# Optimization experiments

Measured on AMD Instinct MI355X. Metric: run time of the kernel, lower is better.

The kernel has to match this reference:

```python
"""Hybrid bidirectional encoder trunk (DEPTH layers) applied to two request batches with shared weights.

Each layer: pre-RMSNorm -> ONE combined input projection whose columns are partitioned among
  A) bidirectional gated linear attention (GLA, chunked, low-rank data-dependent decay, one scan per direction),
  B) chunked spatial-gating MLP (gMLP SGU, 128-position chunks, per-group 128x128 position mixing),
  C) windowed grouped-query attention (|i-j| <= 128) with learned per-head sink logit, QK-norm and partial rotary,
each branch multiplied by its own SiLU gate path, projected to D_MODEL (row blocks of w_br), merged with
per-channel sigmoid gates computed from the normalised input, then ONE output projection and a residual add.

Inputs:  x_prompt (BATCH, SEQ, D_MODEL), x_sample (DEC_BATCH, DEC_SEQ, D_MODEL), weights stacked over DEPTH.
Outputs: (y_prompt (BATCH, SEQ, D_MODEL), y_sample (DEC_BATCH, DEC_SEQ, D_MODEL)).
"""
import jax, jax.numpy as jnp
from jax import lax
import numpy as np

D_MODEL = 4096
BATCH = 8
SEQ = 2048
DEPTH = 2
DEC_BATCH = 1
DEC_SEQ = 16384

HEAD_DIM = 128
GLA_WIDTH = 3 * D_MODEL // 8
GLA_DV = 2 * HEAD_DIM
GLA_HEADS = GLA_WIDTH // GLA_DV
GLA_DK = HEAD_DIM
GLA_QK_WIDTH = GLA_HEADS * GLA_DK
GLA_CHUNK = 64
GLA_GATE_RANK = 16
GLA_GATE_TAU = 16.0
SGU_WIDTH = D_MODEL // 4
SGU_CHUNK = 128
SGU_GROUP_DIM = 128
SGU_GROUPS = SGU_WIDTH // SGU_GROUP_DIM
ATT_WIDTH = 3 * D_MODEL // 8
ATT_Q_HEADS = ATT_WIDTH // HEAD_DIM
ATT_KV_HEADS = 4
ATT_GROUP = ATT_Q_HEADS // ATT_KV_HEADS
ATT_KV_WIDTH = ATT_KV_HEADS * HEAD_DIM
WINDOW = 128
ROPE_THETA = 500000.0
ROPE_DIMS = HEAD_DIM // 4
N_BRANCH = 3
MIX_WIDTH = GLA_WIDTH + SGU_WIDTH + ATT_WIDTH
SPLIT_SIZES = (GLA_QK_WIDTH, GLA_QK_WIDTH, GLA_WIDTH, 2 * GLA_GATE_RANK, GLA_WIDTH,
               SGU_WIDTH, SGU_WIDTH, SGU_WIDTH,
               ATT_WIDTH, ATT_KV_WIDTH, ATT_KV_WIDTH, ATT_WIDTH,
               N_BRANCH * D_MODEL)
N_IN = sum(SPLIT_SIZES)
NORM_EPS = 1e-6
LN_EPS = 1e-5


def _rms_norm(x, gain):
    xf = x.astype(jnp.float32)
    y = xf * lax.rsqrt(jnp.mean(xf * xf, axis=-1, keepdims=True) + NORM_EPS)
    return (y * gain.astype(jnp.float32)).astype(x.dtype)


def _layer_norm(x, gain, bias):
    xf = x.astype(jnp.float32)
    mu = jnp.mean(xf, axis=-1, keepdims=True)
    xc = xf - mu
    y = xc * lax.rsqrt(jnp.mean(xc * xc, axis=-1, keepdims=True) + LN_EPS)
    return (y * gain.astype(jnp.float32) + bias.astype(jnp.float32)).astype(x.dtype)


def _partial_rope(x):
    S = x.shape[1]
    inv_freq = ROPE_THETA ** (-jnp.arange(0, ROPE_DIMS, 2, dtype=jnp.float32) / ROPE_DIMS)
    ang = jnp.arange(S, dtype=jnp.float32)[:, None] * inv_freq[None, :]
    cos = jnp.cos(ang)[None, :, None, :]
    sin = jnp.sin(ang)[None, :, None, :]
    xf = x.astype(jnp.float32)
    half = ROPE_DIMS // 2
    x1 = xf[..., :half]
    x2 = xf[..., half:ROPE_DIMS]
    out = jnp.concatenate([x1 * cos - x2 * sin, x2 * cos + x1 * sin, xf[..., ROPE_DIMS:]], axis=-1)
    return out.astype(x.dtype)


def _gla_chunked(q, k, v, log_a):
    B, S, H, DK = q.shape
    DV = v.shape[-1]
    C = GLA_CHUNK
    NC = S // C

    def to_chunks(t):
        return t.astype(jnp.float32).reshape(B, NC, C, H, t.shape[-1]).transpose(1, 0, 3, 2, 4)

    qc = to_chunks(q) * (DK ** -0.5)
    kc = to_chunks(k)
    vc = to_chunks(v)
    gc = to_chunks(log_a)
    lower = jnp.tril(jnp.ones((C, C), dtype=bool))

    def step(state, inp):
        qi, ki, vi, gi = inp
        b = jnp.cumsum(gi, axis=2)
        b_last = b[:, :, -1:, :]
        o_inter = jnp.einsum('bhtd,bhde->bhte', qi * jnp.exp(b), state)
        diff = b[:, :, :, None, :] - b[:, :, None, :, :]
        decay = jnp.exp(jnp.where(lower[:, :, None], diff, -jnp.inf))
        scores = jnp.einsum('bhtsd,bhsd->bhts', qi[:, :, :, None, :] * decay, ki)
        o_intra = jnp.einsum('bhts,bhse->bhte', scores, vi)
        new_state = (jnp.exp(b_last[:, :, 0, :, None]) * state
                     + jnp.einsum('bhsd,bhse->bhde', ki * jnp.exp(b_last - b), vi))
        return new_state, o_inter + o_intra

    state0 = jnp.zeros((B, H, DK, DV), jnp.float32)
    _, o = lax.scan(step, state0, (qc, kc, vc, gc))
    return o.transpose(1, 0, 3, 2, 4).reshape(B, S, H, DV)


def _window_attention(q, k, v, sink):
    B, S = q.shape[:2]
    nb = S // WINDOW
    qb = q.reshape(B, nb, WINDOW, ATT_KV_HEADS, ATT_GROUP, HEAD_DIM)
    pad = ((0, 0), (WINDOW, WINDOW), (0, 0), (0, 0))
    kp = jnp.pad(k, pad).reshape(B, nb + 2, WINDOW, ATT_KV_HEADS, HEAD_DIM)
    vp = jnp.pad(v, pad).reshape(B, nb + 2, WINDOW, ATT_KV_HEADS, HEAD_DIM)
    kb = jnp.concatenate([kp[:, :-2], kp[:, 1:-1], kp[:, 2:]], axis=2)
    vb = jnp.concatenate([vp[:, :-2], vp[:, 1:-1], vp[:, 2:]], axis=2)
    s = jnp.einsum('bnqhgd,bnkhd->bnhgqk', qb, kb,
                   preferred_element_type=jnp.float32) * (HEAD_DIM ** -0.5)
    blk = jnp.arange(nb)[:, None, None]
    qpos = blk * WINDOW + jnp.arange(WINDOW)[None, :, None]
    kpos = blk * WINDOW - WINDOW + jnp.arange(3 * WINDOW)[None, None, :]
    valid = (jnp.abs(kpos - qpos) <= WINDOW) & (kpos >= 0) & (kpos < S)
    s = jnp.where(valid[None, :, None, None], s, -jnp.inf)
    sink_logit = jnp.broadcast_to(
        sink.astype(jnp.float32).reshape(1, 1, ATT_KV_HEADS, ATT_GROUP, 1, 1), s.shape[:-1] + (1,))
    p = jax.nn.softmax(jnp.concatenate([s, sink_logit], axis=-1), axis=-1)[..., :-1]
    o = jnp.einsum('bnhgqk,bnkhd->bnqhgd', p.astype(v.dtype), vb)
    return o.reshape(B, S, ATT_Q_HEADS * HEAD_DIM)


def _layer(x, norm_gain, w_in, gla_gate_up, gla_gate_bias, gla_norm_gain,
           sgu_ln_gain, sgu_ln_bias, sgu_w, sgu_b, q_norm_gain, k_norm_gain, sink,
           gate_bias, w_br, w_out):
    B, S, _ = x.shape
    h = _rms_norm(x, norm_gain) @ w_in
    split_idx = [int(i) for i in np.cumsum(SPLIT_SIZES)[:-1]]
    (a_q, a_k, a_v, a_lr, a_gate, b_u, b_v, b_gate,
     c_q, c_k, c_v, c_gate, g_merge) = jnp.split(h, split_idx, axis=-1)

    qa = a_q.reshape(B, S, GLA_HEADS, GLA_DK)
    ka = a_k.reshape(B, S, GLA_HEADS, GLA_DK)
    va = a_v.reshape(B, S, GLA_HEADS, GLA_DV)
    lr = a_lr.reshape(B, S, 2, GLA_GATE_RANK)
    z = jnp.einsum('bsjr,jrk->bsjk', lr, gla_gate_up) + gla_gate_bias
    log_a = (jax.nn.log_sigmoid(z.astype(jnp.float32)) / GLA_GATE_TAU).reshape(B, S, 2, GLA_HEADS, GLA_DK)
    fwd = _gla_chunked(qa, ka, va, log_a[:, :, 0])
    rev = lambda t: jnp.flip(t, axis=1)
    bwd = rev(_gla_chunked(rev(qa), rev(ka), rev(va), rev(log_a[:, :, 1])))
    o_a = _rms_norm(fwd + bwd, gla_norm_gain).astype(x.dtype).reshape(B, S, GLA_WIDTH) * jax.nn.silu(a_gate)

    u = jax.nn.gelu(b_u)
    vv = _layer_norm(jax.nn.gelu(b_v), sgu_ln_gain, sgu_ln_bias)
    vr = vv.reshape(B, S // SGU_CHUNK, SGU_CHUNK, SGU_GROUPS, SGU_GROUP_DIM)
    mixed = jnp.einsum('gpq,bnqgc->bnpgc', sgu_w, vr) + sgu_b.T[None, None, :, :, None]
    o_b = u * mixed.reshape(B, S, SGU_WIDTH) * jax.nn.silu(b_gate)

    qc = _partial_rope(_rms_norm(c_q.reshape(B, S, ATT_Q_HEADS, HEAD_DIM), q_norm_gain))
    kc = _partial_rope(_rms_norm(c_k.reshape(B, S, ATT_KV_HEADS, HEAD_DIM), k_norm_gain))
    vc = c_v.reshape(B, S, ATT_KV_HEADS, HEAD_DIM)
    o_c = _window_attention(qc, kc, vc, sink) * jax.nn.silu(c_gate)

    gates = jax.nn.sigmoid(g_merge.reshape(B, S, N_BRANCH, D_MODEL) + gate_bias)
    y_a = o_a @ w_br[:GLA_WIDTH]
    y_b = o_b @ w_br[GLA_WIDTH:GLA_WIDTH + SGU_WIDTH]
    y_c = o_c @ w_br[GLA_WIDTH + SGU_WIDTH:]
    merged = gates[:, :, 0] * y_a + gates[:, :, 1] * y_b + gates[:, :, 2] * y_c
    return x + merged @ w_out


def setup_inputs(seed: int = 0) -> dict:
    key = jax.random.key(seed)
    ks = jax.random.split(key, 17)
    nrm = jax.random.normal
    f32 = jnp.float32
    return {
        "x_prompt": nrm(ks[0], (BATCH, SEQ, D_MODEL), f32),
        "x_sample": nrm(ks[1], (DEC_BATCH, DEC_SEQ, D_MODEL), f32),
        "norm_gain": 1.0 + 0.02 * nrm(ks[2], (DEPTH, D_MODEL), f32),
        "w_in": nrm(ks[3], (DEPTH, D_MODEL, N_IN), f32) * (D_MODEL ** -0.5),
        "gla_gate_up": nrm(ks[4], (DEPTH, 2, GLA_GATE_RANK, GLA_QK_WIDTH), f32) * (GLA_GATE_RANK ** -0.5),
        "gla_gate_bias": 0.1 * nrm(ks[5], (DEPTH, 2, GLA_QK_WIDTH), f32),
        "gla_norm_gain": 1.0 + 0.02 * nrm(ks[6], (DEPTH, GLA_DV), f32),
        "sgu_ln_gain": 1.0 + 0.02 * nrm(ks[7], (DEPTH, SGU_WIDTH), f32),
        "sgu_ln_bias": 0.02 * nrm(ks[8], (DEPTH, SGU_WIDTH), f32),
        "sgu_w": nrm(ks[9], (DEPTH, SGU_GROUPS, SGU_CHUNK, SGU_CHUNK), f32) * (SGU_CHUNK ** -0.5),
        "sgu_b": 1.0 + 0.02 * nrm(ks[10], (DEPTH, SGU_GROUPS, SGU_CHUNK), f32),
        "q_norm_gain": 1.0 + 0.02 * nrm(ks[11], (DEPTH, HEAD_DIM), f32),
        "k_norm_gain": 1.0 + 0.02 * nrm(ks[12], (DEPTH, HEAD_DIM), f32),
        "sink": 0.5 * nrm(ks[13], (DEPTH, ATT_Q_HEADS), f32),
        "gate_bias": 0.1 * nrm(ks[14], (DEPTH, N_BRANCH, D_MODEL), f32),
        "w_br": nrm(ks[15], (DEPTH, MIX_WIDTH, D_MODEL), f32) * (MIX_WIDTH ** -0.5),
        "w_out": nrm(ks[16], (DEPTH, D_MODEL, D_MODEL), f32) * (D_MODEL ** -0.5),
    }


def reference(x_prompt, x_sample, norm_gain, w_in, gla_gate_up, gla_gate_bias, gla_norm_gain,
              sgu_ln_gain, sgu_ln_bias, sgu_w, sgu_b, q_norm_gain, k_norm_gain, sink,
              gate_bias, w_br, w_out):
    y_prompt = x_prompt
    y_sample = x_sample
    for l in range(DEPTH):
        params = (norm_gain[l], w_in[l], gla_gate_up[l], gla_gate_bias[l], gla_norm_gain[l],
                  sgu_ln_gain[l], sgu_ln_bias[l], sgu_w[l], sgu_b[l], q_norm_gain[l],
                  k_norm_gain[l], sink[l], gate_bias[l], w_br[l], w_out[l])
        y_prompt = _layer(y_prompt, *params)
        y_sample = _layer(y_sample, *params)
    return (y_prompt, y_sample)
```

## Files before the change

kernel.hip:

```cpp
#include <hip/hip_runtime.h>
#include <cstdio>
#include <cstdint>

#ifndef MFMA_SGU
#define MFMA_SGU 1
#endif
#ifndef MFMA_ATT
#define MFMA_ATT 1
#endif
#ifndef MFMA_GLA
#define MFMA_GLA 1
#endif
#ifndef MK_N_LAUNCHES
#define MK_N_LAUNCHES 1
#endif

namespace pg8 {
#define PG8_LAS __attribute__((address_space(3)))
typedef unsigned short bf16_t;
typedef short bf16x8 __attribute__((ext_vector_type(8)));
typedef float f32x4 __attribute__((ext_vector_type(4)));
typedef unsigned u32x4 __attribute__((ext_vector_type(4)));
constexpr int BM = 256, BK = 64, HALF = 128, HTB = HALF * BK * 2, STAGE_BYTES = 8 * HTB, NXCD = 8, WGM = 8;

__host__ __device__ __forceinline__ int lds_byte(int r, int c) { const int st = (r >> 4) * 2 + (c >> 5), rr = r & 15, cc = c & 31, ob = rr * 64 + cc * 2; return st * 1024 + (ob ^ (((ob >> 9) & 1) << 5)); }
__host__ __device__ __forceinline__ void stage_rc(int b, int& R, int& C) { const int st = b / 1024, sb = b % 1024, swz = sb ^ (((sb >> 9) & 1) << 5); R = (st >> 1) * 16 + swz / 64; C = (st & 1) * 32 + (swz % 64) / 2; }
__host__ __device__ __forceinline__ int perm32(int rho) { const int n = rho >> 4, i = rho & 15; return 8 * (i >> 2) + 4 * n + (i & 3); }

struct Unit { int pm, pn, k0, nt, tag; };
struct Gemm { const bf16_t* A; const bf16_t* Bt; int lda, ldb; };

__host__ __device__ __forceinline__ void static_tile(int L, int nM, int nN, int& pm, int& pn) {
    const int nwg = nM * nN; int wgid = L;
    { const int q = nwg / NXCD, r = nwg % NXCD, xcd = wgid % NXCD, off = wgid / NXCD; wgid = (xcd < r ? xcd * (q + 1) : r * (q + 1) + (xcd - r) * q) + off; }
    const int nig = WGM * nN, gid = wgid / nig, fm = gid * WGM, gsz = (nM - fm) < WGM ? (nM - fm) : WGM;
    pm = fm + ((wgid % nig) % gsz); pn = (wgid % nig) / gsz;
}

__device__ __forceinline__ unsigned cvt_pk_bf16(float lo, float hi) { unsigned r; asm volatile("v_cvt_pk_bf16_f32 %0, %1, %2" : "=v"(r) : "v"(lo), "v"(hi)); return r; }

template <class Epi, class Sched, bool ALIGN_EPI, bool SP2>
__device__ __forceinline__ void gemm_phase(PG8_LAS unsigned char* lds, const Gemm g, const Sched& S, const Epi& E) {
    const int tid = threadIdx.x, wid = __builtin_amdgcn_readfirstlane(tid >> 6), lane = tid & 63, wr = wid >> 2, wc = wid & 3, fr = lane & 15, fq = lane >> 4;
    unsigned voffA[2], voffB[2];
#pragma unroll
    for (int i = 0; i < 2; ++i) { int R, C; stage_rc(tid * 16 + i * 8192, R, C); const int Rb = Epi::PERM ? ((R & ~31) + perm32(R & 31)) : R;
        voffA[i] = (unsigned)(R * g.lda + C) * 2u; voffB[i] = (unsigned)(Rb * g.ldb + C) * 2u; }
    const size_t kstep = (size_t)(BK * 2);
    const size_t hstepA = (size_t)HALF * g.lda * 2, hstepB = (size_t)HALF * g.ldb * 2;
    const unsigned ldsw = (unsigned)wid * 1024u;
    const int aoff = lds_byte(wr * 64 + fr, fq * 8), boff = lds_byte(wc * 32 + fr, fq * 8);
#define PG8_SA(b, h) (((b) * 2 + (h)) * HTB)
#define PG8_SB(b, h) ((4 + (b) * 2 + (h)) * HTB)
#define PG8_STAGE(bufoff, gbase, voff) do { _Pragma("unroll") for (int _i = 0; _i < 2; ++_i) \
        __builtin_amdgcn_global_load_lds((const unsigned*)((const char*)(gbase) + (voff)[_i]), (PG8_LAS unsigned*)(lds + (bufoff) + ldsw + _i * 8192), 16, 0, 0); } while (0)
#define PG8_LDA(dst, b, h) do { _Pragma("unroll") for (int m = 0; m < 4; ++m) _Pragma("unroll") for (int k = 0; k < 2; ++k) dst[m][k] = *(const PG8_LAS bf16x8*)(lds + PG8_SA(b, h) + aoff + m * 2048 + k * 1024); } while (0)
#define PG8_LDB(dst, b, h) do { _Pragma("unroll") for (int n = 0; n < 2; ++n) _Pragma("unroll") for (int k = 0; k < 2; ++k) dst[n][k] = *(const PG8_LAS bf16x8*)(lds + PG8_SB(b, h) + boff + n * 2048 + k * 1024); } while (0)
#define PG8_MMA(ai, bj, At, Bt) do { __builtin_amdgcn_s_setprio(1); _Pragma("unroll") for (int m = 0; m < 4; ++m) _Pragma("unroll") for (int n = 0; n < 2; ++n) _Pragma("unroll") for (int k = 0; k < 2; ++k) \
        acc[ai][bj][m][n] = __builtin_amdgcn_mfma_f32_16x16x32_bf16(Bt[n][k], At[m][k], acc[ai][bj][m][n], 0, 0, 0); __builtin_amdgcn_s_setprio(0); } while (0)
#define PG8_WAIT_V(n) asm volatile("s_waitcnt vmcnt(" #n ")" ::: "memory")
#define PG8_WAIT_L(n) asm volatile("s_waitcnt lgkmcnt(" #n ")" ::: "memory")
#define PG8_BAR __builtin_amdgcn_s_barrier()
#define PG8_SCHED __builtin_amdgcn_sched_barrier(0)
    Unit cur, nxt; int ui = 0;
    if (!S.next(0, cur)) return;
    f32x4 acc[2][2][4][2];
#pragma unroll
    for (int a = 0; a < 2; ++a)
#pragma unroll
        for (int b = 0; b < 2; ++b)
#pragma unroll
            for (int m = 0; m < 4; ++m)
#pragma unroll
                for (int n = 0; n < 2; ++n) acc[a][b][m][n] = (f32x4){0.f, 0.f, 0.f, 0.f};
    bf16x8 At[4][2], B0[2][2], B1[2][2];
    const char* cA = (const char*)g.A + ((size_t)cur.pm * BM * g.lda + cur.k0) * 2; const char* cB = (const char*)g.Bt + ((size_t)cur.pn * BM * g.ldb + cur.k0) * 2;
    if constexpr (SP2) {
        PG8_STAGE(PG8_SB(0, 0), cB, voffB); PG8_STAGE(PG8_SB(0, 1), cB + hstepB, voffB); PG8_STAGE(PG8_SA(0, 0), cA, voffA); PG8_STAGE(PG8_SA(0, 1), cA + hstepA, voffA);
        if (wr == 1) PG8_BAR;
        PG8_WAIT_V(2); PG8_BAR;
        PG8_STAGE(PG8_SB(1, 0), cB + kstep, voffB); PG8_STAGE(PG8_SA(1, 0), cA + kstep, voffA); PG8_STAGE(PG8_SB(1, 1), cB + hstepB + kstep, voffB);
        PG8_WAIT_V(6); PG8_BAR;
    } else {
        PG8_STAGE(PG8_SB(0, 0), cB, voffB); PG8_STAGE(PG8_SA(0, 0), cA, voffA); PG8_STAGE(PG8_SB(0, 1), cB + hstepB, voffB); PG8_STAGE(PG8_SA(0, 1), cA + hstepA, voffA);
        if (wr == 1) PG8_BAR;
        PG8_WAIT_V(4); PG8_BAR;
        PG8_STAGE(PG8_SB(1, 0), cB + kstep, voffB); PG8_STAGE(PG8_SA(1, 0), cA + kstep, voffA); PG8_STAGE(PG8_SB(1, 1), cB + hstepB + kstep, voffB);
        PG8_WAIT_V(6); PG8_BAR;
    }
    for (;;) {
        const bool has_next = S.next(ui + 1, nxt);
        const char* nA = has_next ? (const char*)g.A + ((size_t)nxt.pm * BM * g.lda + nxt.k0) * 2 : cA; const char* nB = has_next ? (const char*)g.Bt + ((size_t)nxt.pn * BM * g.ldb + nxt.k0) * 2 : cB;
        const int nt = cur.nt;
        for (int t = 0; t < nt; t += 2) {
            const bool last = (t == nt - 2);
            const char* a1 = cA + (size_t)(t + 1) * kstep;
            const char* a2 = last ? nA : cA + (size_t)(t + 2) * kstep; const char* b2 = last ? nB : cB + (size_t)(t + 2) * kstep;
            const char* a3 = a2 + kstep; const char* b3 = b2 + kstep;
            if constexpr (SP2) {
            PG8_LDB(B0, 0, 0); PG8_LDB(B1, 0, 1); PG8_SCHED; PG8_LDA(At, 0, 0); PG8_STAGE(PG8_SA(1, 1), a1 + hstepA, voffA);
            PG8_WAIT_V(8); PG8_WAIT_L(0); PG8_BAR; PG8_MMA(0, 0, At, B0); PG8_MMA(0, 1, At, B1); PG8_BAR; PG8_SCHED;
            PG8_LDA(At, 0, 1); PG8_STAGE(PG8_SB(0, 0), b2, voffB); PG8_STAGE(PG8_SB(0, 1), b2 + hstepB, voffB); PG8_STAGE(PG8_SA(0, 0), a2, voffA);
            PG8_WAIT_V(8); PG8_WAIT_L(0); PG8_BAR; PG8_MMA(1, 0, At, B0); PG8_MMA(1, 1, At, B1); PG8_BAR; PG8_SCHED;
            PG8_LDB(B0, 1, 0); PG8_LDB(B1, 1, 1); PG8_SCHED; PG8_LDA(At, 1, 0); PG8_STAGE(PG8_SA(0, 1), a2 + hstepA, voffA);
            PG8_WAIT_V(8); PG8_WAIT_L(0); PG8_BAR; PG8_MMA(0, 0, At, B0); PG8_MMA(0, 1, At, B1); PG8_BAR; PG8_SCHED;
            PG8_LDA(At, 1, 1); PG8_STAGE(PG8_SB(1, 0), b3, voffB); PG8_STAGE(PG8_SB(1, 1), b3 + hstepB, voffB); PG8_STAGE(PG8_SA(1, 0), a3, voffA);
            PG8_WAIT_V(8); PG8_WAIT_L(0); PG8_BAR; PG8_MMA(1, 0, At, B0); PG8_MMA(1, 1, At, B1); PG8_BAR; PG8_SCHED;
            } else {
            PG8_LDB(B0, 0, 0); PG8_SCHED; PG8_LDA(At, 0, 0); PG8_STAGE(PG8_SA(1, 1), a1 + hstepA, voffA);
            PG8_WAIT_L(8); PG8_BAR; PG8_WAIT_L(0); PG8_MMA(0, 0, At, B0); PG8_BAR; PG8_SCHED;
            PG8_LDB(B1, 0, 1); PG8_STAGE(PG8_SB(0, 0), b2, voffB);
            PG8_BAR; PG8_WAIT_L(0); PG8_MMA(0, 1, At, B1); PG8_BAR;
            PG8_LDA(At, 0, 1); PG8_STAGE(PG8_SA(0, 0), a2, voffA);
            PG8_BAR; PG8_WAIT_L(0); PG8_MMA(1, 0, At, B0); PG8_BAR; PG8_SCHED;
            PG8_STAGE(PG8_SB(0, 1), b2 + hstepB, voffB);
            PG8_WAIT_V(6); PG8_BAR; PG8_MMA(1, 1, At, B1); PG8_BAR;
            PG8_LDB(B0, 1, 0); PG8_SCHED; PG8_LDA(At, 1, 0); PG8_STAGE(PG8_SA(0, 1), a2 + hstepA, voffA);
            PG8_WAIT_L(8); PG8_BAR; PG8_WAIT_L(0); PG8_MMA(0, 0, At, B0); PG8_BAR; PG8_SCHED;
            PG8_LDB(B1, 1, 1); PG8_STAGE(PG8_SB(1, 0), b3, voffB);
            PG8_BAR; PG8_WAIT_L(0); PG8_MMA(0, 1, At, B1); PG8_BAR;
            PG8_LDA(At, 1, 1); PG8_STAGE(PG8_SA(1, 0), a3, voffA);
            PG8_BAR; PG8_WAIT_L(0); PG8_MMA(1, 0, At, B0); PG8_BAR; PG8_SCHED;
            PG8_STAGE(PG8_SB(1, 1), b3 + hstepB, voffB);
            PG8_WAIT_V(6); PG8_BAR; PG8_MMA(1, 1, At, B1); PG8_BAR;
            }
        }
        if constexpr (ALIGN_EPI) { if (wr == 0) PG8_BAR; }
        E(acc, cur, wr, wc, fr, fq);
        if (!has_next) break;
#pragma unroll
        for (int a = 0; a < 2; ++a)
#pragma unroll
            for (int b = 0; b < 2; ++b)
#pragma unroll
                for (int m = 0; m < 4; ++m)
#pragma unroll
                    for (int n = 0; n < 2; ++n) acc[a][b][m][n] = (f32x4){0.f, 0.f, 0.f, 0.f};
        cur = nxt; cA = nA; cB = nB; ++ui;
        if constexpr (ALIGN_EPI) { if (wr == 1) PG8_BAR; }
    }
    PG8_WAIT_V(0);
    if constexpr (!ALIGN_EPI) { if (wr == 0) PG8_BAR; }
    PG8_BAR;
#undef PG8_SA
#undef PG8_SB
#undef PG8_STAGE
#undef PG8_LDA
#undef PG8_LDB
#undef PG8_MMA
#undef PG8_WAIT_V
#undef PG8_WAIT_L
#undef PG8_BAR
#undef PG8_SCHED
}
}

constexpr int NWAVES = 8;
constexpr int T = 32768, TP = 16384;
constexpr int D = 4096, NIN = 24096, DEPTH = 2;
constexpr int HP = 24064;
constexpr int NBROWS = 24320;
constexpr int C_AQ = 0, C_AK = 768, C_AV = 1536, C_AG = 3072, C_BU = 4608, C_BV = 5632, C_BG = 6656, C_CQ = 7680, C_CK = 9216, C_CV = 9728, C_CG = 10240, C_GM = 11776, C_LR = 24064;
constexpr int O_A = 0, O_B = 1536, O_C = 2560;
constexpr int N_PHASES = 17;
constexpr int N_LAUNCHES = MK_N_LAUNCHES;

constexpr size_t MiB = 1u << 20;
constexpr size_t WS_CTL = 0, CTL_ZERO_BYTES = 1 * MiB;
constexpr size_t WS_ROPE = 1 * MiB;
constexpr size_t WS_WIN = 3 * MiB, WIN_BYTES = (size_t)NBROWS * D * 2;
constexpr size_t WS_WBR = WS_WIN + 2 * 190 * MiB, WSQ_BYTES = (size_t)D * D * 2;
constexpr size_t WS_WOUT = WS_WBR + 64 * MiB;
constexpr size_t WS_XN = WS_WOUT + 64 * MiB;
constexpr size_t WS_H = WS_XN + 256 * MiB;
constexpr size_t WS_ST = WS_H + 1504 * MiB;
constexpr size_t WS_MG = WS_ST + 384 * MiB;
constexpr size_t WS_LR = WS_MG + 256 * MiB;
constexpr size_t WS_DECC = WS_LR + 8 * MiB;
constexpr size_t WS_END = WS_DECC + 4 * MiB;
static_assert(WIN_BYTES <= 190 * MiB && (size_t)T * HP * 2 <= 1504 * MiB, "ws map");
constexpr int CW_TMO = 0, CW_CODE = 1;
constexpr int CW_BAR = 4096;

constexpr int RING_OFF = 0, RING_BYTES = 131072;
constexpr int LDSCTL_OFF = RING_BYTES, MISC_OFF = LDSCTL_OFF + 320;
constexpr int LDS_BYTES = 147456;

#define GAS __attribute__((address_space(1)))
#define LAS __attribute__((address_space(3)))
typedef unsigned short bf16;
typedef unsigned v4u __attribute__((ext_vector_type(4)));
typedef unsigned v2u __attribute__((ext_vector_type(2)));
typedef float f32x4 __attribute__((ext_vector_type(4)));
typedef GAS unsigned gu32;
#define RLX_AGENT __ATOMIC_RELAXED, __HIP_MEMORY_SCOPE_AGENT
#define LDS_WAIT() asm volatile("s_waitcnt lgkmcnt(0)" ::: "memory")
#define VM_WAIT() asm volatile("s_waitcnt vmcnt(0)" ::: "memory")
__device__ __forceinline__ unsigned f2bf(float f) { unsigned u = __builtin_bit_cast(unsigned, f); return (u + 0x7fffu + ((u >> 16) & 1u)) >> 16; }
__device__ __forceinline__ unsigned pk2(float lo, float hi) { return f2bf(lo) | (f2bf(hi) << 16); }
__device__ __forceinline__ float bflo(unsigned w) { return __uint_as_float(w << 16); }
__device__ __forceinline__ float bfhi(unsigned w) { return __uint_as_float(w & 0xffff0000u); }
__device__ __forceinline__ float bf1(bf16 v) { return __uint_as_float((unsigned)v << 16); }
__device__ __forceinline__ float sigm(float x) { return __builtin_amdgcn_rcpf(1.0f + __builtin_amdgcn_exp2f(-1.44269504089f * x)); }

#define XB_TMO      128
#define XB_XCNT(j)  (256  + 64 * (j))
#define XB_XSUB(j)  (1280 + 64 * (j))
#define XB_XGEN(j)  (2304 + 64 * (j))
#define XB_TOP      3328
#define XB_TOPGEN   3392
#define XCD_BAR_WORDS 3456
#define XB_SPIN_CAP (1u << 24)
__device__ __forceinline__ unsigned xb_ld(unsigned* p)              { return __hip_atomic_load(p, __ATOMIC_RELAXED, __HIP_MEMORY_SCOPE_AGENT); }
__device__ __forceinline__ unsigned xb_add(unsigned* p, unsigned v) { return __hip_atomic_fetch_add(p, v, __ATOMIC_RELAXED, __HIP_MEMORY_SCOPE_AGENT); }
__device__ __forceinline__ unsigned xb_xcc_id() { return (unsigned)__builtin_amdgcn_s_getreg((3 << 11) | 20) & 0xFu; }
#define XB_SPIN(cond, bar) do { unsigned _sp = 0; while (cond) { __builtin_amdgcn_s_sleep(1); \
    if ((++_sp & 255u) == 0u) { if (xb_ld(&(bar)[XB_TMO])) break; if (_sp > XB_SPIN_CAP) { atomicAdd(&(bar)[XB_TMO], 1u); break; } } } } while (0)
struct XcdBarrier { unsigned* bar; unsigned x; volatile LAS unsigned* st; };
__device__ __forceinline__ XcdBarrier xcd_barrier_post(unsigned* bar, volatile LAS unsigned* st) {
    XcdBarrier b; b.bar = bar; b.x = xb_xcc_id(); b.st = st;
    if (threadIdx.x == 0) (void)xb_add(&bar[XB_XCNT(b.x)], 1u);
    return b;
}
__device__ __forceinline__ void xcd_barrier_complete(unsigned* bar, unsigned x, unsigned& nloc, unsigned& nx) {
    const unsigned G = gridDim.x * gridDim.y * gridDim.z;
    unsigned sum, cnt, mine, sp = 0u;
    for (;;) {
        sum = 0u; cnt = 0u; mine = 0u;
#pragma unroll
        for (unsigned j = 0; j < 16; ++j) { const unsigned c = xb_ld(&bar[XB_XCNT(j)]); sum += c; cnt += (c > 0u) ? 1u : 0u; mine = (j == x) ? c : mine; }
        if (sum == G) break;
        __builtin_amdgcn_s_sleep(1);
        if ((++sp & 255u) == 0u) { if (xb_ld(&bar[XB_TMO])) break; if (sp > XB_SPIN_CAP) { atomicAdd(&bar[XB_TMO], 1u); break; } }
    }
    nloc = mine > 0u ? mine : 1u; nx = cnt > 0u ? cnt : 1u;
}
__device__ __forceinline__ void xcd_barrier(const XcdBarrier& b) {
    asm volatile("s_waitcnt vmcnt(0)" ::: "memory");
    __syncthreads();
    if (threadIdx.x == 0) {
        unsigned* bar = b.bar;
        __builtin_amdgcn_s_waitcnt(0);
        unsigned nloc = b.st[0], nx = b.st[1];
        if (nloc == 0u) { xcd_barrier_complete(bar, b.x, nloc, nx); b.st[0] = nloc; b.st[1] = nx; }
        const unsigned old = xb_add(&bar[XB_XSUB(b.x)], 1u);
        const unsigned gen = old / nloc;
        if (old + 1u == (gen + 1u) * nloc) {
            __builtin_amdgcn_fence(__ATOMIC_RELEASE, "agent");
            asm volatile("s_waitcnt vmcnt(0)" ::: "memory");
            const unsigned og = xb_add(&bar[XB_TOP], 1u);
            const unsigned tg = og / nx;
            if (og + 1u == (tg + 1u) * nx) xb_add(&bar[XB_TOPGEN], 1u);
            else XB_SPIN(xb_ld(&bar[XB_TOPGEN]) == tg, bar);
            __builtin_amdgcn_fence(__ATOMIC_ACQUIRE, "agent");
            xb_add(&bar[XB_XGEN(b.x)], 1u);
            asm volatile("s_waitcnt vmcnt(0)" ::: "memory");
        } else {
            XB_SPIN(xb_ld(&bar[XB_XGEN(b.x)]) == gen, bar);
            __builtin_amdgcn_fence(__ATOMIC_ACQUIRE, "agent");
            asm volatile("s_waitcnt vmcnt(0)" ::: "memory");
        }
    }
    __syncthreads();
}

struct Args { const float* in[17]; float* out; unsigned char* ws; int ph_lo, ph_hi; };
struct Frame {
    LAS unsigned char* lds;
    int vcu, G;
};
#define PHASE_IDS() int tid_ = threadIdx.x; asm volatile("" : "+v"(tid_)); const int tid = tid_, lane = tid & 63, wave = __builtin_amdgcn_readfirstlane(tid >> 6); (void)tid; (void)lane; (void)wave
__device__ __forceinline__ float wave_sum(float v) {
#pragma unroll
    for (int o = 1; o < 64; o <<= 1) v += __shfl_xor(v, o);
    return v;
}
__device__ __forceinline__ float wave_max(float v) {
#pragma unroll
    for (int o = 1; o < 64; o <<= 1) v = fmaxf(v, __shfl_xor(v, o));
    return v;
}

__device__ __forceinline__ void transpose_item(const float* W, int Nsrc, int nsrc0, const float* kgain, bf16* WT, int K, int ndst0, int k0, LAS float* scr, int lane) {
#pragma unroll 8
    for (int i = 0; i < 32; ++i) { const int kk = 2 * i + (lane >> 5); float v = 0.f;
        if (nsrc0 >= 0) { v = W[(size_t)(k0 + kk) * Nsrc + nsrc0 + (lane & 31)]; if (kgain) v *= kgain[k0 + kk]; }
        scr[kk * 33 + (lane & 31)] = v; }
    LDS_WAIT(); asm volatile("" ::: "memory");
    const int c = lane & 7;
#pragma unroll
    for (int j = 0; j < 4; ++j) { const int n = (lane >> 3) + 8 * j; const LAS float* s = scr + (8 * c) * 33 + n;
        v4u o; o.x = pk2(s[0 * 33], s[1 * 33]); o.y = pk2(s[2 * 33], s[3 * 33]); o.z = pk2(s[4 * 33], s[5 * 33]); o.w = pk2(s[6 * 33], s[7 * 33]);
        *(GAS v4u*)(WT + (size_t)(ndst0 + n) * K + k0 + 8 * c) = o; }
    LDS_WAIT(); asm volatile("" ::: "memory");
}
__device__ __forceinline__ void phase_convert(Frame& F, const Args& a) {
    PHASE_IDS();
    LAS float* scr = (LAS float*)(F.lds + RING_OFF + wave * 16384);
    const int gw = F.vcu * NWAVES + wave, NGW = F.G * NWAVES;
    constexpr int I_IN = 64 * (NBROWS / 32), I_SQ = 64 * (D / 32), I_L = I_IN + 2 * I_SQ;
    for (int it = gw; it < DEPTH * I_L; it += NGW) {
        const int l = it / I_L; int r = it - l * I_L;
        if (r < I_IN) { const int nb = r % (NBROWS / 32), kb = r / (NBROWS / 32); const int nm = nb * 32;
            const int ns = nm < 3072 ? nm : (nm < C_LR ? nm + 32 : (nm < C_LR + 32 ? 3072 + (nm - C_LR) : -1));
            transpose_item(a.in[3] + (size_t)l * D * NIN, NIN, ns, a.in[2] + l * D, (bf16*)(a.ws + WS_WIN + l * (190 * MiB)), D, nm, kb * 64, scr, lane); continue; }
        r -= I_IN;
        if (r < I_SQ) { const int nb = r % (D / 32), kb = r / (D / 32);
            transpose_item(a.in[15] + (size_t)l * D * D, D, nb * 32, nullptr, (bf16*)(a.ws + WS_WBR + l * (32 * MiB)), D, nb * 32, kb * 64, scr, lane); continue; }
        r -= I_SQ;
        { const int nb = r % (D / 32), kb = r / (D / 32);
            transpose_item(a.in[16] + (size_t)l * D * D, D, nb * 32, nullptr, (bf16*)(a.ws + WS_WOUT + l * (32 * MiB)), D, nb * 32, kb * 64, scr, lane); }
    }
    float2* rt = (float2*)(a.ws + WS_ROPE);
    for (int e = (F.vcu * NWAVES + wave) * 64 + lane; e < 16384 * 16; e += F.G * NWAVES * 64) {
        const int pos = e >> 4, i = e & 15;
        const float inv = (float)pow(500000.0, -(double)(2 * i) / 32.0);
        const float ang = (float)pos * inv;
        double s, c; sincos((double)ang, &s, &c);
        rt[e] = make_float2((float)c, (float)s);
    }
}

__device__ __forceinline__ void phase_rmsnorm(Frame& F, const Args& a, int layer) {
    PHASE_IDS();
    const int gw = F.vcu * NWAVES + wave, NGW = F.G * NWAVES;
    bf16* XN = (bf16*)(a.ws + WS_XN);
    for (int m = gw; m < T; m += NGW) {
        const float* xrow = layer == 0 ? (m < TP ? a.in[0] + (size_t)m * D : a.in[1] + (size_t)(m - TP) * D) : a.out + (size_t)m * D;
        const GAS f32x4* xr = (const GAS f32x4*)xrow + lane;
        f32x4 v[16]; float s = 0.f;
#pragma unroll
        for (int j = 0; j < 16; ++j) { v[j] = xr[64 * j]; s += (v[j].x * v[j].x + v[j].y * v[j].y) + (v[j].z * v[j].z + v[j].w * v[j].w); }
        const float rstd = 1.0f / sqrtf(wave_sum(s) * (1.f / D) + 1e-6f);
        GAS v2u* o8 = (GAS v2u*)(XN + (size_t)m * D) + lane;
#pragma unroll
        for (int j = 0; j < 16; ++j) { v2u w; w.x = pk2(v[j].x * rstd, v[j].y * rstd); w.y = pk2(v[j].z * rstd, v[j].w * rstd); o8[64 * j] = w; }
    }
}

struct Sched1 {
    int c, G;
    __device__ __forceinline__ bool next(int i, pg8::Unit& u) const {
        long L = (long)i * G + c;
        if (L < 128 * 94) { pg8::static_tile((int)L, 128, 94, u.pm, u.pn); u.k0 = 0; u.nt = 64; u.tag = 0; return true; }
        L -= 128 * 94;
        if (L < 256) { u.pm = (int)(L >> 1); u.pn = 94; u.k0 = (int)(L & 1) * 2048; u.nt = 32; u.tag = (int)(L & 1); return true; }
        return false;
    }
};
struct Sched2 {
    int c, G;
    __device__ __forceinline__ bool next(int i, pg8::Unit& u) const {
        const int j = i / 3, seg = i - 3 * j; const long L = (long)j * G + c;
        if (L >= 128 * 16) return false;
        pg8::static_tile((int)L, 128, 16, u.pm, u.pn); u.tag = seg;
        u.k0 = seg == 0 ? 0 : (seg == 1 ? 1536 : 2560); u.nt = seg == 1 ? 16 : 24; return true;
    }
};
struct Sched3 {
    int c, G;
    __device__ __forceinline__ bool next(int i, pg8::Unit& u) const {
        const long L = (long)i * G + c; if (L >= 128 * 16) return false;
        pg8::static_tile((int)L, 128, 16, u.pm, u.pn); u.k0 = 0; u.nt = 64; u.tag = 0; return true;
    }
};
struct Epi1 {
    static constexpr bool PERM = true;
    bf16* H; float* LR; const float* gbias;
    __device__ __forceinline__ void operator()(const f32x4 (&acc)[2][2][4][2], const pg8::Unit& u, int wr, int wc, int fr, int fq) const {
        using namespace pg8;
        const int row0 = u.pm * BM + wr * 64 + fr;
        if (u.pn == 94) {
            if (wc == 0) { float* base = LR + (size_t)u.tag * T * 32 + 8 * fq;
#pragma unroll
                for (int ai = 0; ai < 2; ++ai)
#pragma unroll
                    for (int m = 0; m < 4; ++m) { float* rp = base + (size_t)(row0 + ai * HALF + m * 16) * 32;
                        *(f32x4*)rp = acc[ai][0][m][0]; *(f32x4*)(rp + 4) = acc[ai][0][m][1]; } }
            return;
        }
        const int pn = u.pn;
        const int act = pn < 12 ? 0 : (pn < 18 ? 1 : (pn < 26 ? 2 : (pn < 30 ? 1 : (pn < 40 ? 0 : (pn < 46 ? 1 : 3)))));
        const int col0 = pn * BM + wc * 32 + 8 * fq;
        if (act == 0) {
#pragma unroll
            for (int ai = 0; ai < 2; ++ai)
#pragma unroll
                for (int m = 0; m < 4; ++m) { bf16* rowp = H + (size_t)(row0 + ai * HALF + m * 16) * HP + col0;
#pragma unroll
                    for (int bj = 0; bj < 2; ++bj) { const f32x4 v0 = acc[ai][bj][m][0], v1 = acc[ai][bj][m][1];
                        u32x4 w; w.x = cvt_pk_bf16(v0[0], v0[1]); w.y = cvt_pk_bf16(v0[2], v0[3]); w.z = cvt_pk_bf16(v1[0], v1[1]); w.w = cvt_pk_bf16(v1[2], v1[3]);
                        *(u32x4*)(rowp + bj * HALF) = w; } }
            return;
        }
        f32x4 bv[2][2];
#pragma unroll
        for (int bj = 0; bj < 2; ++bj)
#pragma unroll
            for (int n = 0; n < 2; ++n) bv[bj][n] = act == 3 ? *(const f32x4*)(gbias + (pn - 46) * BM + wc * 32 + 8 * fq + bj * HALF + 4 * n) : (f32x4){0.f, 0.f, 0.f, 0.f};
#pragma unroll
        for (int ai = 0; ai < 2; ++ai)
#pragma unroll
            for (int m = 0; m < 4; ++m) { bf16* rowp = H + (size_t)(row0 + ai * HALF + m * 16) * HP + col0;
#pragma unroll
                for (int bj = 0; bj < 2; ++bj) { float x[8];
#pragma unroll
                    for (int j = 0; j < 4; ++j) { x[j] = acc[ai][bj][m][0][j] + bv[bj][0][j]; x[4 + j] = acc[ai][bj][m][1][j] + bv[bj][1][j]; }
#pragma unroll
                    for (int j = 0; j < 8; ++j) { const float xx = x[j];
                        const float arg = act == 2 ? 1.5957691216f * (xx + 0.044715f * xx * xx * xx) : xx;
                        const float s = sigm(arg);
                        x[j] = act == 3 ? s : xx * s; }
                    u32x4 w; w.x = cvt_pk_bf16(x[0], x[1]); w.y = cvt_pk_bf16(x[2], x[3]); w.z = cvt_pk_bf16(x[4], x[5]); w.w = cvt_pk_bf16(x[6], x[7]);
                    *(u32x4*)(rowp + bj * HALF) = w; } }
    }
};
struct Epi2 {
    static constexpr bool PERM = true;
    const bf16* H; bf16* MG;
    __device__ __forceinline__ void operator()(const f32x4 (&acc)[2][2][4][2], const pg8::Unit& u, int wr, int wc, int fr, int fq) const {
        using namespace pg8;
        const int row0 = u.pm * BM + wr * 64 + fr, col0 = u.pn * BM + wc * 32 + 8 * fq, seg = u.tag;
#pragma unroll
        for (int ai = 0; ai < 2; ++ai)
#pragma unroll
            for (int m = 0; m < 4; ++m) { const size_t row = (size_t)(row0 + ai * HALF + m * 16);
                const bf16* gp = H + row * HP + C_GM + seg * D + col0; bf16* mp = MG + row * D + col0;
#pragma unroll
                for (int bj = 0; bj < 2; ++bj) { const u32x4 gw = *(const u32x4*)(gp + bj * HALF);
                    float x[8];
#pragma unroll
                    for (int j = 0; j < 4; ++j) { x[j] = acc[ai][bj][m][0][j]; x[4 + j] = acc[ai][bj][m][1][j]; }
                    x[0] *= bflo(gw.x); x[1] *= bfhi(gw.x); x[2] *= bflo(gw.y); x[3] *= bfhi(gw.y); x[4] *= bflo(gw.z); x[5] *= bfhi(gw.z); x[6] *= bflo(gw.w); x[7] *= bfhi(gw.w);
                    if (seg > 0) { const u32x4 pw = *(const u32x4*)(mp + bj * HALF);
                        x[0] += bflo(pw.x); x[1] += bfhi(pw.x); x[2] += bflo(pw.y); x[3] += bfhi(pw.y); x[4] += bflo(pw.z); x[5] += bfhi(pw.z); x[6] += bflo(pw.w); x[7] += bfhi(pw.w); }
                    u32x4 w; w.x = cvt_pk_bf16(x[0], x[1]); w.y = cvt_pk_bf16(x[2], x[3]); w.z = cvt_pk_bf16(x[4], x[5]); w.w = cvt_pk_bf16(x[6], x[7]);
                    *(u32x4*)(mp + bj * HALF) = w; } }
    }
};
struct Epi3 {
    static constexpr bool PERM = false;
    const float* xp; const float* xs; float* out; int layer;
    __device__ __forceinline__ void operator()(const f32x4 (&acc)[2][2][4][2], const pg8::Unit& u, int wr, int wc, int fr, int fq) const {
        using namespace pg8;
        const int row0 = u.pm * BM + wr * 64 + fr, col0 = u.pn * BM + wc * 32 + 4 * fq;
#pragma unroll
        for (int ai = 0; ai < 2; ++ai)
#pragma unroll
            for (int m = 0; m < 4; ++m) { const int row = row0 + ai * HALF + m * 16;
                const float* xr = (layer == 0 ? (row < TP ? xp + (size_t)row * D : xs + (size_t)(row - TP) * D) : out + (size_t)row * D) + col0;
                float* op = out + (size_t)row * D + col0;
#pragma unroll
                for (int bj = 0; bj < 2; ++bj)
#pragma unroll
                    for (int n = 0; n < 2; ++n) { const f32x4 xv = *(const f32x4*)(xr + bj * HALF + n * 16); *(f32x4*)(op + bj * HALF + n * 16) = xv + acc[ai][bj][m][n]; } }
    }
};

__device__ __forceinline__ void phase_prep(Frame& F, const Args& a, int layer) {
    PHASE_IDS();
    const int gw = F.vcu * NWAVES + wave, NGW = F.G * NWAVES;
    bf16* H = (bf16*)(a.ws + WS_H);
    const float2* rt = (const float2*)(a.ws + WS_ROPE);
    const float* qg = a.in[11] + layer * 128; const float* kg = a.in[12] + layer * 128;
    for (int it = gw; it < T * 16; it += NGW) {
        const int row = it >> 4, h = it & 15; const bool isq = h < 12;
        unsigned* p = (unsigned*)(H + (size_t)row * HP + (isq ? C_CQ + h * 128 : C_CK + (h - 12) * 128)) + lane;
        const unsigned w = *p; float x0 = bflo(w), x1 = bfhi(w);
        const float rstd = 1.0f / sqrtf(wave_sum(x0 * x0 + x1 * x1) * (1.f / 128.f) + 1e-6f);
        const float* gn = isq ? qg : kg;
        x0 = x0 * rstd * gn[2 * lane]; x1 = x1 * rstd * gn[2 * lane + 1];
        const int pos = row < TP ? (row & 2047) : row - TP;
        const float p0 = __shfl_xor(x0, 8), p1 = __shfl_xor(x1, 8);
        if (lane < 16) { const int fi = 2 * (lane & 7); const float2 c0 = rt[pos * 16 + fi], c1 = rt[pos * 16 + fi + 1];
            if (lane < 8) { x0 = x0 * c0.x - p0 * c0.y; x1 = x1 * c1.x - p1 * c1.y; }
            else          { x0 = x0 * c0.x + p0 * c0.y; x1 = x1 * c1.x + p1 * c1.y; } }
        if (isq) { x0 *= 0.08838834764831845f; x1 *= 0.08838834764831845f; }
        *p = pk2(x0, x1);
    }
#if !MFMA_SGU
    const float* lg = a.in[7] + layer * 1024; const float* lb = a.in[8] + layer * 1024;
    for (int row = gw; row < T; row += NGW) {
        v4u* p = (v4u*)(H + (size_t)row * HP + C_BV) + lane;
        v4u w0 = p[0], w1 = p[64]; float x[16];
        x[0] = bflo(w0.x); x[1] = bfhi(w0.x); x[2] = bflo(w0.y); x[3] = bfhi(w0.y); x[4] = bflo(w0.z); x[5] = bfhi(w0.z); x[6] = bflo(w0.w); x[7] = bfhi(w0.w);
        x[8] = bflo(w1.x); x[9] = bfhi(w1.x); x[10] = bflo(w1.y); x[11] = bfhi(w1.y); x[12] = bflo(w1.z); x[13] = bfhi(w1.z); x[14] = bflo(w1.w); x[15] = bfhi(w1.w);
        float s = 0.f;
#pragma unroll
        for (int j = 0; j < 16; ++j) s += x[j];
        const float mean = wave_sum(s) * (1.f / 1024.f); float q = 0.f;
#pragma unroll
        for (int j = 0; j < 16; ++j) { x[j] -= mean; q += x[j] * x[j]; }
        const float rstd = 1.0f / sqrtf(wave_sum(q) * (1.f / 1024.f) + 1e-5f);
#pragma unroll
        for (int j = 0; j < 16; ++j) { const int c = (j < 8 ? 8 * lane + j : 512 + 8 * lane + (j - 8)); x[j] = x[j] * rstd * lg[c] + lb[c]; }
        w0.x = pk2(x[0], x[1]); w0.y = pk2(x[2], x[3]); w0.z = pk2(x[4], x[5]); w0.w = pk2(x[6], x[7]);
        w1.x = pk2(x[8], x[9]); w1.y = pk2(x[10], x[11]); w1.z = pk2(x[12], x[13]); w1.w = pk2(x[14], x[15]);
        p[0] = w0; p[64] = w1;
    }
#endif
#if MFMA_GLA
    {
        const float* up = a.in[4] + (size_t)layer * 2 * 16 * 768; const float* gb = a.in[5] + layer * 2 * 768;
        const float* LR0 = (const float*)(a.ws + WS_LR); const float* LR1 = LR0 + (size_t)T * 32;
        float* Bc = (float*)(a.ws + WS_MG);
        for (int e = (F.vcu * NWAVES + wave) * 64 + lane; e < 512 * 1536; e += F.G * NWAVES * 64) {
            const int chunk = e / 1536, r = e - chunk * 1536, dir = r / 768, k = r - dir * 768;
            float upv[16];
#pragma unroll
            for (int j = 0; j < 16; ++j) upv[j] = up[(dir * 16 + j) * 768 + k];
            const float bias = gb[dir * 768 + k]; float b = 0.f;
            for (int i = 0; i < 64; ++i) { const size_t row = (size_t)chunk * 64 + (dir == 0 ? i : 63 - i);
                const f32x4* l0 = (const f32x4*)(LR0 + row * 32 + dir * 16); const f32x4* l1 = (const f32x4*)(LR1 + row * 32 + dir * 16);
                float z = bias;
#pragma unroll
                for (int j = 0; j < 4; ++j) { const f32x4 x = l0[j] + l1[j]; z += x.x * upv[4 * j] + x.y * upv[4 * j + 1] + x.z * upv[4 * j + 2] + x.w * upv[4 * j + 3]; }
                const float ls = fminf(z, 0.f) - log1pf(expf(-fabsf(z)));
                b += ls * (1.f / 16.f); Bc[row * 1536 + r] = b; }
        }
    }
#endif
#if !MFMA_GLA
    const float* up = a.in[4] + (size_t)layer * 2 * 16 * 768; const float* gb = a.in[5] + layer * 2 * 768;
    const float* LR0 = (const float*)(a.ws + WS_LR); const float* LR1 = LR0 + (size_t)T * 32;
    float* DEC = (float*)(a.ws + WS_MG);
    for (size_t e = (size_t)(F.vcu * NWAVES + wave) * 64 + lane; e < (size_t)T * 1536; e += (size_t)F.G * NWAVES * 64) {
        const int row = (int)(e / 1536), r = (int)(e - (size_t)row * 1536), dir = r / 768, k = r - dir * 768;
        float z = gb[dir * 768 + k];
#pragma unroll
        for (int j = 0; j < 16; ++j) z += (LR0[(size_t)row * 32 + dir * 16 + j] + LR1[(size_t)row * 32 + dir * 16 + j]) * up[(dir * 16 + j) * 768 + k];
        const float ls = fminf(z, 0.f) - log1pf(expf(-fabsf(z)));
        DEC[e] = expf(ls * (1.f / 16.f));
    }
#endif
}

__device__ __forceinline__ void phase_mix_naive(Frame& F, const Args& a, int layer) {
    PHASE_IDS();
    bf16* H = (bf16*)(a.ws + WS_H); bf16* O = (bf16*)(a.ws + WS_XN);
#if !MFMA_SGU
    {
        const float* W = a.in[9] + (size_t)layer * 8 * 128 * 128; const float* sb = a.in[10] + layer * 8 * 128;
        const int c = tid & 127, pq = tid >> 7;
        for (int it = blockIdx.x; it < 256 * 8; it += F.G) {
            const int chunk = it >> 3, g = it & 7; const size_t r0 = (size_t)chunk * 128;
            for (int pp = 0; pp < 32; ++pp) { const int p = pp * 4 + pq; const float* wr = W + ((size_t)g * 128 + p) * 128;
                float acc = 0.f;
                for (int q = 0; q < 128; ++q) acc += wr[q] * bf1(H[(r0 + q) * HP + C_BV + g * 128 + c]);
                const size_t row = r0 + p;
                const float u = bf1(H[row * HP + C_BU + g * 128 + c]), sg = bf1(H[row * HP + C_BG + g * 128 + c]);
                O[row * D + O_B + g * 128 + c] = (bf16)f2bf((acc + sb[g * 128 + p]) * u * sg); }
        }
    }
#endif
#if !MFMA_ATT
    {
        LAS float* wq = (LAS float*)(F.lds + RING_OFF + wave * 2048);
        LAS float* sc = wq + 128;
        const float* sink = a.in[13] + layer * 12;
        const int gw = F.vcu * NWAVES + wave, NGW = F.G * NWAVES;
        for (int it = gw; it < T * 12; it += NGW) {
            const int row = it / 12, hq = it - row * 12, kvh = hq / 3;
            const int s0 = row < TP ? (row & ~2047) : TP, L = row < TP ? 2048 : 16384, qpos = row - s0;
            { const unsigned w = *((const unsigned*)(H + (size_t)row * HP + C_CQ + hq * 128) + lane); wq[2 * lane] = bflo(w); wq[2 * lane + 1] = bfhi(w); }
            LDS_WAIT(); asm volatile("" ::: "memory");
            float mx = -INFINITY;
            for (int pass = 0; pass < 5; ++pass) { const int jj = pass * 64 + lane, kpos = qpos - 128 + jj; float s = -INFINITY;
                if (jj <= 256 && kpos >= 0 && kpos < L) { const v4u* kr = (const v4u*)(H + (size_t)(s0 + kpos) * HP + C_CK + kvh * 128); float d = 0.f;
#pragma unroll 4
                    for (int i = 0; i < 16; ++i) { const v4u w = kr[i]; const LAS float* q8 = wq + 8 * i;
                        d += q8[0] * bflo(w.x) + q8[1] * bfhi(w.x) + q8[2] * bflo(w.y) + q8[3] * bfhi(w.y) + q8[4] * bflo(w.z) + q8[5] * bfhi(w.z) + q8[6] * bflo(w.w) + q8[7] * bfhi(w.w); }
                    s = d; }
                sc[jj] = s; mx = fmaxf(mx, s); }
            const float sk = sink[hq];
            const float m = fmaxf(wave_max(mx), sk);
            LDS_WAIT(); asm volatile("" ::: "memory");
            float ps = 0.f;
            for (int pass = 0; pass < 5; ++pass) { const int jj = pass * 64 + lane; const float s = sc[jj]; const float p = (s == -INFINITY) ? 0.f : __expf(s - m); sc[jj] = p; ps += p; }
            const float denom = wave_sum(ps) + __expf(sk - m);
            LDS_WAIT(); asm volatile("" ::: "memory");
            float o0 = 0.f, o1 = 0.f;
            const int jlo = qpos >= 128 ? 0 : 128 - qpos, jhi = (qpos + 128 < L) ? 256 : (L - 1 - qpos + 128);
            for (int jj = jlo; jj <= jhi; ++jj) { const float p = sc[jj]; const unsigned w = *((const unsigned*)(H + (size_t)(s0 + qpos - 128 + jj) * HP + C_CV + kvh * 128) + lane);
                o0 += p * bflo(w); o1 += p * bfhi(w); }
            const float inv = 1.0f / denom;
            const unsigned gwd = *((const unsigned*)(H + (size_t)row * HP + C_CG + hq * 128) + lane);
            *((unsigned*)(O + (size_t)row * D + O_C + hq * 128) + lane) = pk2(o0 * inv * bflo(gwd), o1 * inv * bfhi(gwd));
            LDS_WAIT(); asm volatile("" ::: "memory");
        }
    }
#endif
    __syncthreads();
    if (blockIdx.x < 108) {
        const int b = blockIdx.x, seq = b / 12, hd = (b % 12) >> 1, dir = b & 1;
        const int s0 = seq < 8 ? seq * 2048 : TP, L = seq < 8 ? 2048 : 16384;
        LAS float* la = (LAS float*)(F.lds + RING_OFF + 32768); LAS float* lq = la + 128; LAS float* lk = lq + 128; LAS float* lo = lk + 128;
        const float* DEC = (const float*)(a.ws + WS_MG);
        float* OUT = (float*)(a.ws + WS_ST) + (size_t)dir * T * 1536;
        const int dv = tid & 255, half = tid >> 8;
        float S[64];
#pragma unroll
        for (int j = 0; j < 64; ++j) S[j] = 0.f;
        float na = 0.f, nq = 0.f, nk = 0.f, nv;
        { const size_t p = (size_t)(dir == 0 ? s0 : s0 + L - 1);
          if (tid < 128) { na = DEC[p * 1536 + dir * 768 + hd * 128 + tid]; nq = bf1(H[p * HP + C_AQ + hd * 128 + tid]) * 0.08838834764831845f; nk = bf1(H[p * HP + C_AK + hd * 128 + tid]); }
          nv = bf1(H[p * HP + C_AV + hd * 256 + dv]); }
        for (int t = 0; t < L; ++t) {
            const size_t p = (size_t)(dir == 0 ? s0 + t : s0 + L - 1 - t);
            if (tid < 128) { la[tid] = na; lq[tid] = nq; lk[tid] = nk; }
            const float v = nv;
            __syncthreads();
            if (t + 1 < L) { const size_t pn = (size_t)(dir == 0 ? p + 1 : p - 1);
                if (tid < 128) { na = DEC[pn * 1536 + dir * 768 + hd * 128 + tid]; nq = bf1(H[pn * HP + C_AQ + hd * 128 + tid]) * 0.08838834764831845f; nk = bf1(H[pn * HP + C_AK + hd * 128 + tid]); }
                nv = bf1(H[pn * HP + C_AV + hd * 256 + dv]); }
            float acc = 0.f;
#pragma unroll
            for (int j = 0; j < 64; ++j) { const int dk = half * 64 + j; S[j] = la[dk] * S[j] + lk[dk] * v; acc += lq[dk] * S[j]; }
            if (half == 1) lo[dv] = acc;
            __syncthreads();
            if (half == 0) OUT[p * 1536 + hd * 256 + dv] = acc + lo[dv];
        }
    }
}

__device__ __forceinline__ void phase_gla_fin(Frame& F, const Args& a, int layer) {
    PHASE_IDS();
    const int gw = F.vcu * NWAVES + wave, NGW = F.G * NWAVES;
    const bf16* H = (const bf16*)(a.ws + WS_H); bf16* O = (bf16*)(a.ws + WS_XN);
    const float* OF = (const float*)(a.ws + WS_ST); const float* OB = OF + (size_t)T * 1536;
    const float* gn = a.in[6] + layer * 256;
    for (int it = gw; it < T * 6; it += NGW) {
        const int row = it / 6, hd = it - row * 6;
        const f32x4 f = *((const f32x4*)(OF + (size_t)row * 1536 + hd * 256) + lane), b = *((const f32x4*)(OB + (size_t)row * 1536 + hd * 256) + lane);
        const f32x4 s = f + b;
        const float rstd = 1.0f / sqrtf(wave_sum((s.x * s.x + s.y * s.y) + (s.z * s.z + s.w * s.w)) * (1.f / 256.f) + 1e-6f);
        const f32x4 g = *((const f32x4*)gn + lane);
        const v2u gt = *((const v2u*)(H + (size_t)row * HP + C_AG + hd * 256) + lane);
        v2u w; w.x = pk2(s.x * rstd * g.x * bflo(gt.x), s.y * rstd * g.y * bfhi(gt.x)); w.y = pk2(s.z * rstd * g.z * bflo(gt.y), s.w * rstd * g.w * bfhi(gt.y));
        *((v2u*)(O + (size_t)row * D + O_A + hd * 256) + lane) = w;
    }
}


typedef short bf16x8 __attribute__((ext_vector_type(8)));
#define MFMA16(a_, b_, c_) __builtin_amdgcn_mfma_f32_16x16x32_bf16(a_, b_, c_, 0, 0, 0)
__device__ __forceinline__ bf16x8 ldsfrag(const LAS unsigned char* base, int pitch, int row0, int k0, int fr, int fq) {
    return *(const LAS bf16x8*)(base + (row0 + fr) * pitch + (k0 + 8 * fq) * 2);
}
__device__ __forceinline__ void unpack8(const v4u w, float* x) { x[0] = bflo(w.x); x[1] = bfhi(w.x); x[2] = bflo(w.y); x[3] = bfhi(w.y); x[4] = bflo(w.z); x[5] = bfhi(w.z); x[6] = bflo(w.w); x[7] = bfhi(w.w); }

__device__ __forceinline__ void phase_sgu(Frame& F, const Args& a, int layer) {
    PHASE_IDS();
    const int fr = lane & 15, fq = lane >> 4;
    constexpr int PIT = 272;
    LAS unsigned char* VT = F.lds + RING_OFF;
    LAS unsigned char* WA = VT + 128 * PIT;
    LAS float* STt = (LAS float*)(WA + 128 * PIT);
    const bf16* H = (const bf16*)(a.ws + WS_H); bf16* O = (bf16*)(a.ws + WS_XN);
    const float* lg = a.in[7] + layer * 1024; const float* lb = a.in[8] + layer * 1024;
    const float* W = a.in[9] + (size_t)layer * 8 * 128 * 128; const float* sb = a.in[10] + layer * 8 * 128;
    for (int chunk = blockIdx.x; chunk < 256; chunk += F.G) {
        const size_t r0 = (size_t)chunk * 128;
        __syncthreads();
        for (int i = 0; i < 16; ++i) { const size_t row = r0 + 16 * wave + i;
            const v4u* p = (const v4u*)(H + row * HP + C_BV) + lane; float x[16]; unpack8(p[0], x); unpack8(p[64], x + 8);
            float s = 0.f;
#pragma unroll
            for (int j = 0; j < 16; ++j) s += x[j];
            const float mean = wave_sum(s) * (1.f / 1024.f); float q = 0.f;
#pragma unroll
            for (int j = 0; j < 16; ++j) { const float d = x[j] - mean; q += d * d; }
            const float rstd = 1.0f / sqrtf(wave_sum(q) * (1.f / 1024.f) + 1e-5f);
            if (lane == 0) { STt[2 * (16 * wave + i)] = mean; STt[2 * (16 * wave + i) + 1] = rstd; } }
        __syncthreads();
        for (int g = 0; g < 8; ++g) {
            { const int q = tid & 127, cb = (tid >> 7) * 32; const v4u* src = (const v4u*)(H + (r0 + q) * HP + C_BV + g * 128 + cb); const float st_x = STt[2 * q], st_y = STt[2 * q + 1];
#pragma unroll
              for (int i = 0; i < 4; ++i) { float x[8]; unpack8(src[i], x);
#pragma unroll
                  for (int j = 0; j < 8; ++j) { const int c = cb + 8 * i + j; const float y = (x[j] - st_x) * st_y * lg[g * 128 + c] + lb[g * 128 + c];
                      *(LAS bf16*)(VT + c * PIT + q * 2) = (bf16)f2bf(y); } } }
            { const int p = tid >> 2, qb = (tid & 3) * 32; const f32x4* src = (const f32x4*)(W + ((size_t)g * 128 + p) * 128 + qb);
#pragma unroll
              for (int i = 0; i < 4; ++i) { const f32x4 u0 = src[2 * i], u1 = src[2 * i + 1]; v4u w; w.x = pk2(u0.x, u0.y); w.y = pk2(u0.z, u0.w); w.z = pk2(u1.x, u1.y); w.w = pk2(u1.z, u1.w);
                  *(LAS v4u*)(WA + p * PIT + (qb + 8 * i) * 2) = w; } }
            __syncthreads();
            f32x4 acc[8];
#pragma unroll
            for (int n = 0; n < 8; ++n) acc[n] = (f32x4){0.f, 0.f, 0.f, 0.f};
#pragma unroll
            for (int ks = 0; ks < 4; ++ks) { const bf16x8 af = ldsfrag(WA, PIT, 16 * wave, 32 * ks, fr, fq);
#pragma unroll
                for (int n = 0; n < 8; ++n) acc[n] = MFMA16(ldsfrag(VT, PIT, 16 * n, 32 * ks, fr, fq), af, acc[n]); }
            const int p = 16 * wave + fr; const size_t row = r0 + p; const float sbv = sb[g * 128 + p];
#pragma unroll
            for (int n = 0; n < 8; ++n) { const int c = g * 128 + 16 * n + 4 * fq;
                const v2u gu = *(const v2u*)(H + row * HP + C_BU + c), sg = *(const v2u*)(H + row * HP + C_BG + c);
                v2u w; w.x = pk2((acc[n][0] + sbv) * bflo(gu.x) * bflo(sg.x), (acc[n][1] + sbv) * bfhi(gu.x) * bfhi(sg.x));
                w.y = pk2((acc[n][2] + sbv) * bflo(gu.y) * bflo(sg.y), (acc[n][3] + sbv) * bfhi(gu.y) * bfhi(sg.y));
                *(v2u*)(O + row * D + O_B + c) = w; }
            __syncthreads();
        }
    }
}

__device__ __forceinline__ void phase_attn(Frame& F, const Args& a, int layer) {
    PHASE_IDS();
    const int fr = lane & 15, fq = lane >> 4;
    constexpr int PIT = 272;
    LAS unsigned char* Kt = F.lds + RING_OFF;
    LAS unsigned char* Vt = Kt + 128 * PIT;
    LAS unsigned char* Pm = Vt + 128 * PIT;
    const bf16* H = (const bf16*)(a.ws + WS_H); bf16* O = (bf16*)(a.ws + WS_XN);
    const float* sink = a.in[13] + layer * 12;
    for (int u = blockIdx.x; u < 256 * 12; u += F.G) {
        const int qb = u / 12, hq = u - qb * 12, kvh = hq / 3;
        const int r0 = qb * 128, s0 = r0 < TP ? (r0 & ~2047) : TP, nblk = r0 < TP ? 16 : 128, qi = (r0 - s0) >> 7;
        const size_t qrow = (size_t)(r0 + 16 * wave + fr);
        bf16x8 qf[4];
#pragma unroll
        for (int ks = 0; ks < 4; ++ks) qf[ks] = *(const bf16x8*)(H + qrow * HP + C_CQ + hq * 128 + 32 * ks + 8 * fq);
        float m = sink[hq], l = fq == 0 ? 1.f : 0.f;
        f32x4 Oa[8];
#pragma unroll
        for (int n = 0; n < 8; ++n) Oa[n] = (f32x4){0.f, 0.f, 0.f, 0.f};
        for (int t = -1; t <= 1; ++t) {
            const int kbi = qi + t; if (kbi < 0 || kbi >= nblk) continue;
            const size_t kr0 = (size_t)(s0 + kbi * 128);
            __syncthreads();
            { const int key = tid >> 2, db = (tid & 3) * 32; const v4u* src = (const v4u*)(H + (kr0 + key) * HP + C_CK + kvh * 128 + db);
#pragma unroll
              for (int i = 0; i < 4; ++i) *(LAS v4u*)(Kt + key * PIT + (db + 8 * i) * 2) = src[i]; }
            { const int key = tid & 127, db = (tid >> 7) * 32; const v4u* src = (const v4u*)(H + (kr0 + key) * HP + C_CV + kvh * 128 + db);
#pragma unroll
              for (int i = 0; i < 4; ++i) { const v4u w = src[i]; const unsigned ww[4] = {w.x, w.y, w.z, w.w};
#pragma unroll
                  for (int j = 0; j < 4; ++j) { *(LAS bf16*)(Vt + (db + 8 * i + 2 * j) * PIT + key * 2) = (bf16)(ww[j] & 0xffffu); *(LAS bf16*)(Vt + (db + 8 * i + 2 * j + 1) * PIT + key * 2) = (bf16)(ww[j] >> 16); } } }
            __syncthreads();
            f32x4 S[8];
#pragma unroll
            for (int n = 0; n < 8; ++n) S[n] = (f32x4){0.f, 0.f, 0.f, 0.f};
#pragma unroll
            for (int ks = 0; ks < 4; ++ks)
#pragma unroll
                for (int n = 0; n < 8; ++n) S[n] = MFMA16(ldsfrag(Kt, PIT, 16 * n, 32 * ks, fr, fq), qf[ks], S[n]);
            const int qi_ = 16 * wave + fr; float mx = -INFINITY;
#pragma unroll
            for (int n = 0; n < 8; ++n)
#pragma unroll
                for (int j = 0; j < 4; ++j) { const int kj = 16 * n + 4 * fq + j; const bool ok = t == 0 || (t < 0 ? kj >= qi_ : kj <= qi_);
                    const float sv = ok ? S[n][j] : -INFINITY; S[n][j] = sv; mx = fmaxf(mx, sv); }
            mx = fmaxf(mx, __shfl_xor(mx, 16)); mx = fmaxf(mx, __shfl_xor(mx, 32));
            const float mn = fmaxf(m, mx), alpha = __expf(m - mn); m = mn;
            float ps = 0.f;
#pragma unroll
            for (int n = 0; n < 8; ++n) { float p0 = __expf(S[n][0] - mn), p1 = __expf(S[n][1] - mn), p2 = __expf(S[n][2] - mn), p3 = __expf(S[n][3] - mn);
                ps += (p0 + p1) + (p2 + p3); v2u w; w.x = pk2(p0, p1); w.y = pk2(p2, p3);
                *(LAS v2u*)(Pm + (16 * wave + fr) * PIT + (16 * n + 4 * fq) * 2) = w; Oa[n] = Oa[n] * alpha; }
            l = l * alpha + ps;
            LDS_WAIT(); asm volatile("" ::: "memory");
#pragma unroll
            for (int ks = 0; ks < 4; ++ks) { const bf16x8 pf = ldsfrag(Pm, PIT, 16 * wave, 32 * ks, fr, fq);
#pragma unroll
                for (int n = 0; n < 8; ++n) Oa[n] = MFMA16(ldsfrag(Vt, PIT, 16 * n, 32 * ks, fr, fq), pf, Oa[n]); }
        }
        l += __shfl_xor(l, 16); l += __shfl_xor(l, 32);
        const float inv = 1.0f / l;
#pragma unroll
        for (int n = 0; n < 8; ++n) { const int d = hq * 128 + 16 * n + 4 * fq; const v2u gt = *(const v2u*)(H + qrow * HP + C_CG + d);
            v2u w; w.x = pk2(Oa[n][0] * inv * bflo(gt.x), Oa[n][1] * inv * bfhi(gt.x)); w.y = pk2(Oa[n][2] * inv * bflo(gt.y), Oa[n][3] * inv * bfhi(gt.y));
            *(v2u*)(O + qrow * D + O_C + d) = w; }
    }
}

__device__ __forceinline__ void phase_gla_c1(Frame& F, const Args& a, int layer) {
    PHASE_IDS();
    const int fr = lane & 15, fq = lane >> 4;
    constexpr int PV = 144;
    LAS unsigned char* VT = F.lds + RING_OFF;
    LAS unsigned char* K1T = VT + 256 * PV;
    const bf16* H = (const bf16*)(a.ws + WS_H); const float* Bc = (const float*)(a.ws + WS_MG);
    bf16* STb = (bf16*)(a.ws + WS_ST); float* DECC = (float*)(a.ws + WS_DECC);
    for (int u = blockIdx.x; u < 512 * 6; u += F.G) {
        const int c = u / 6, hd = u - c * 6; const size_t r0 = (size_t)c * 64;
        __syncthreads();
        { const int s = tid & 63, dvb = (tid >> 6) * 32; const v4u* src = (const v4u*)(H + (r0 + s) * HP + C_AV + hd * 256 + dvb);
#pragma unroll
          for (int i = 0; i < 4; ++i) { const v4u w = src[i]; const unsigned ww[4] = {w.x, w.y, w.z, w.w};
#pragma unroll
              for (int j = 0; j < 4; ++j) { *(LAS bf16*)(VT + (dvb + 8 * i + 2 * j) * PV + s * 2) = (bf16)(ww[j] & 0xffffu); *(LAS bf16*)(VT + (dvb + 8 * i + 2 * j + 1) * PV + s * 2) = (bf16)(ww[j] >> 16); } } }
#pragma unroll
        for (int dir = 0; dir < 2; ++dir) { const int s = tid & 63, dkb = (tid >> 6) * 16;
            const v4u* ksrc = (const v4u*)(H + (r0 + s) * HP + C_AK + hd * 128 + dkb); const f32x4* bsrc = (const f32x4*)(Bc + (r0 + s) * 1536 + dir * 768 + hd * 128 + dkb);
            float kx[16]; unpack8(ksrc[0], kx); unpack8(ksrc[1], kx + 8);
#pragma unroll
            for (int i = 0; i < 4; ++i) { const f32x4 bb = bsrc[i];
#pragma unroll
                for (int j = 0; j < 4; ++j) *(LAS bf16*)(K1T + (dir * 128 + dkb + 4 * i + j) * PV + s * 2) = (bf16)f2bf(kx[4 * i + j] * __expf(-bb[j])); } }
        __syncthreads();
#pragma unroll
        for (int dir = 0; dir < 2; ++dir) {
            f32x4 acc[2][8];
#pragma unroll
            for (int m = 0; m < 2; ++m)
#pragma unroll
                for (int n = 0; n < 8; ++n) acc[m][n] = (f32x4){0.f, 0.f, 0.f, 0.f};
#pragma unroll
            for (int ks = 0; ks < 2; ++ks) { const bf16x8 a0 = ldsfrag(VT, PV, 32 * wave, 32 * ks, fr, fq), a1 = ldsfrag(VT, PV, 32 * wave + 16, 32 * ks, fr, fq);
#pragma unroll
                for (int n = 0; n < 8; ++n) { const bf16x8 bfr = ldsfrag(K1T + dir * 128 * PV, PV, 16 * n, 32 * ks, fr, fq); acc[0][n] = MFMA16(bfr, a0, acc[0][n]); acc[1][n] = MFMA16(bfr, a1, acc[1][n]); } }
            const size_t lastrow = r0 + (dir == 0 ? 63 : 0); const int slot = (c * 6 + hd) * 2 + dir; bf16* dst = STb + (size_t)slot * 32768;
#pragma unroll
            for (int n = 0; n < 8; ++n) { const int dk = 16 * n + 4 * fq; const f32x4 bl = *(const f32x4*)(Bc + lastrow * 1536 + dir * 768 + hd * 128 + dk);
                const float e0 = __expf(bl.x), e1 = __expf(bl.y), e2 = __expf(bl.z), e3 = __expf(bl.w);
#pragma unroll
                for (int m = 0; m < 2; ++m) { const int dv = 32 * wave + 16 * m + fr; v2u w; w.x = pk2(acc[m][n][0] * e0, acc[m][n][1] * e1); w.y = pk2(acc[m][n][2] * e2, acc[m][n][3] * e3);
                    *(v2u*)(dst + dv * 128 + dk) = w; } }
            if (tid < 128) DECC[slot * 128 + tid] = __expf(Bc[lastrow * 1536 + dir * 768 + hd * 128 + tid]);
        }
    }
}
__device__ __forceinline__ void gla_scan_item(int it, bf16* STb, const float* DECC, int lane) {
    int seq, hdir, slab;
    if (it < 768) { seq = 8; hdir = it >> 6; slab = it & 63; } else { const int j = it - 768; const int sh = j >> 6; seq = sh / 12; hdir = sh - seq * 12; slab = j & 63; }
    const int c0 = seq < 8 ? seq * 32 : 256, nc = seq < 8 ? 32 : 256, hd = hdir >> 1, dir = hdir & 1;
    const int e0 = slab * 512 + lane * 8, dk0 = e0 & 127;
    float S[8];
#pragma unroll
    for (int j = 0; j < 8; ++j) S[j] = 0.f;
    for (int st = 0; st < nc; st += 8) {
        v4u kv[8]; f32x4 d0[8], d1[8];
#pragma unroll
        for (int i = 0; i < 8; ++i) { const int c = dir == 0 ? c0 + st + i : c0 + nc - 1 - (st + i); const int slot = (c * 6 + hd) * 2 + dir;
            kv[i] = *(const v4u*)(STb + (size_t)slot * 32768 + e0); d0[i] = *(const f32x4*)(DECC + slot * 128 + dk0); d1[i] = *(const f32x4*)(DECC + slot * 128 + dk0 + 4); }
#pragma unroll
        for (int i = 0; i < 8; ++i) { const int c = dir == 0 ? c0 + st + i : c0 + nc - 1 - (st + i); const int slot = (c * 6 + hd) * 2 + dir;
            v4u w; w.x = pk2(S[0], S[1]); w.y = pk2(S[2], S[3]); w.z = pk2(S[4], S[5]); w.w = pk2(S[6], S[7]);
            *(v4u*)(STb + (size_t)slot * 32768 + e0) = w;
            float x[8]; unpack8(kv[i], x);
            S[0] = d0[i].x * S[0] + x[0]; S[1] = d0[i].y * S[1] + x[1]; S[2] = d0[i].z * S[2] + x[2]; S[3] = d0[i].w * S[3] + x[3];
            S[4] = d1[i].x * S[4] + x[4]; S[5] = d1[i].y * S[5] + x[5]; S[6] = d1[i].z * S[6] + x[6]; S[7] = d1[i].w * S[7] + x[7]; }
    }
}
__device__ __forceinline__ void phase_gla_scan(Frame& F, const Args& a) {
    PHASE_IDS();
    bf16* STb = (bf16*)(a.ws + WS_ST); const float* DECC = (const float*)(a.ws + WS_DECC);
    const int gw = F.vcu * NWAVES + wave, NGW = F.G * NWAVES;
    if (NGW == 2048) { if (gw < 768) gla_scan_item(gw, STb, DECC, lane); else for (int it = gw; it < 768 + 6144; it += 1280) gla_scan_item(it, STb, DECC, lane); }
    else for (int it = gw; it < 768 + 6144; it += NGW) gla_scan_item(it, STb, DECC, lane);
}
__device__ __forceinline__ void phase_gla_c3(Frame& F, const Args& a, int layer) {
    PHASE_IDS();
    const int fr = lane & 15, fq = lane >> 4;
    constexpr int PQ = 272, PV = 144;
    LAS unsigned char* Q1 = F.lds + RING_OFF;
    LAS unsigned char* K1 = Q1 + 2 * 64 * PQ;
    LAS unsigned char* VT = K1 + 2 * 64 * PQ;
    LAS unsigned char* Pm = VT + 256 * PV;
    LAS float* red = (LAS float*)(Pm + 2 * 64 * PV);
    const bf16* H = (const bf16*)(a.ws + WS_H); const float* Bc = (const float*)(a.ws + WS_MG);
    const bf16* STb = (const bf16*)(a.ws + WS_ST); bf16* O = (bf16*)(a.ws + WS_XN);
    const float* gn = a.in[6] + layer * 256;
    for (int u = blockIdx.x; u < 512 * 6; u += F.G) {
        const int c = u / 6, hd = u - c * 6; const size_t r0 = (size_t)c * 64;
        __syncthreads();
#pragma unroll
        for (int dir = 0; dir < 2; ++dir) { const int s = tid >> 3, dkb = (tid & 7) * 16;
            const v4u* qsrc = (const v4u*)(H + (r0 + s) * HP + C_AQ + hd * 128 + dkb); const v4u* ksrc = (const v4u*)(H + (r0 + s) * HP + C_AK + hd * 128 + dkb);
            const f32x4* bsrc = (const f32x4*)(Bc + (r0 + s) * 1536 + dir * 768 + hd * 128 + dkb);
            float qx[16], kx[16]; unpack8(qsrc[0], qx); unpack8(qsrc[1], qx + 8); unpack8(ksrc[0], kx); unpack8(ksrc[1], kx + 8);
#pragma unroll
            for (int i = 0; i < 4; ++i) { const f32x4 bb = bsrc[i];
#pragma unroll
                for (int j = 0; j < 4; ++j) { const float e = __expf(bb[j]); qx[4 * i + j] *= e * 0.08838834764831845f; kx[4 * i + j] *= __builtin_amdgcn_rcpf(e); } }
            v4u w;
            w.x = pk2(qx[0], qx[1]); w.y = pk2(qx[2], qx[3]); w.z = pk2(qx[4], qx[5]); w.w = pk2(qx[6], qx[7]); *(LAS v4u*)(Q1 + (dir * 64 + s) * PQ + dkb * 2) = w;
            w.x = pk2(qx[8], qx[9]); w.y = pk2(qx[10], qx[11]); w.z = pk2(qx[12], qx[13]); w.w = pk2(qx[14], qx[15]); *(LAS v4u*)(Q1 + (dir * 64 + s) * PQ + dkb * 2 + 16) = w;
            w.x = pk2(kx[0], kx[1]); w.y = pk2(kx[2], kx[3]); w.z = pk2(kx[4], kx[5]); w.w = pk2(kx[6], kx[7]); *(LAS v4u*)(K1 + (dir * 64 + s) * PQ + dkb * 2) = w;
            w.x = pk2(kx[8], kx[9]); w.y = pk2(kx[10], kx[11]); w.z = pk2(kx[12], kx[13]); w.w = pk2(kx[14], kx[15]); *(LAS v4u*)(K1 + (dir * 64 + s) * PQ + dkb * 2 + 16) = w; }
        { const int s = tid & 63, dvb = (tid >> 6) * 32; const v4u* src = (const v4u*)(H + (r0 + s) * HP + C_AV + hd * 256 + dvb);
#pragma unroll
          for (int i = 0; i < 4; ++i) { const v4u w = src[i]; const unsigned ww[4] = {w.x, w.y, w.z, w.w};
#pragma unroll
              for (int j = 0; j < 4; ++j) { *(LAS bf16*)(VT + (dvb + 8 * i + 2 * j) * PV + s * 2) = (bf16)(ww[j] & 0xffffu); *(LAS bf16*)(VT + (dvb + 8 * i + 2 * j + 1) * PV + s * 2) = (bf16)(ww[j] >> 16); } } }
        __syncthreads();
        { const int mt = wave >> 1, nt0 = (wave & 1) * 2;
#pragma unroll
          for (int dir = 0; dir < 2; ++dir) { f32x4 sc[2] = {(f32x4){0.f, 0.f, 0.f, 0.f}, (f32x4){0.f, 0.f, 0.f, 0.f}};
#pragma unroll
              for (int ks = 0; ks < 4; ++ks) { const bf16x8 af = ldsfrag(Q1 + dir * 64 * PQ, PQ, 16 * mt, 32 * ks, fr, fq);
#pragma unroll
                  for (int nn = 0; nn < 2; ++nn) sc[nn] = MFMA16(ldsfrag(K1 + dir * 64 * PQ, PQ, 16 * (nt0 + nn), 32 * ks, fr, fq), af, sc[nn]); }
              const int t = 16 * mt + fr;
#pragma unroll
              for (int nn = 0; nn < 2; ++nn) { const int sb_ = 16 * (nt0 + nn) + 4 * fq; float p[4];
#pragma unroll
                  for (int j = 0; j < 4; ++j) { const int s_ = sb_ + j; const bool ok = dir == 0 ? s_ <= t : s_ >= t; p[j] = ok ? sc[nn][j] : 0.f; }
                  v2u w; w.x = pk2(p[0], p[1]); w.y = pk2(p[2], p[3]); *(LAS v2u*)(Pm + (dir * 64 + t) * PV + sb_ * 2) = w; } } }
        __syncthreads();
        f32x4 acc[4][2];
#pragma unroll
        for (int m = 0; m < 4; ++m) { acc[m][0] = (f32x4){0.f, 0.f, 0.f, 0.f}; acc[m][1] = (f32x4){0.f, 0.f, 0.f, 0.f}; }
#pragma unroll
        for (int dir = 0; dir < 2; ++dir) { const int slot = (c * 6 + hd) * 2 + dir; const bf16* Sg = STb + (size_t)slot * 32768;
#pragma unroll
            for (int ks = 0; ks < 4; ++ks) { bf16x8 bfv[2];
#pragma unroll
                for (int n = 0; n < 2; ++n) bfv[n] = *(const bf16x8*)(Sg + (32 * wave + 16 * n + fr) * 128 + 32 * ks + 8 * fq);
#pragma unroll
                for (int m = 0; m < 4; ++m) { const bf16x8 af = ldsfrag(Q1 + dir * 64 * PQ, PQ, 16 * m, 32 * ks, fr, fq); acc[m][0] = MFMA16(bfv[0], af, acc[m][0]); acc[m][1] = MFMA16(bfv[1], af, acc[m][1]); } }
#pragma unroll
            for (int ks = 0; ks < 2; ++ks) { const bf16x8 b0 = ldsfrag(VT, PV, 32 * wave, 32 * ks, fr, fq), b1 = ldsfrag(VT, PV, 32 * wave + 16, 32 * ks, fr, fq);
#pragma unroll
                for (int m = 0; m < 4; ++m) { const bf16x8 af = ldsfrag(Pm + dir * 64 * PV, PV, 16 * m, 32 * ks, fr, fq); acc[m][0] = MFMA16(b0, af, acc[m][0]); acc[m][1] = MFMA16(b1, af, acc[m][1]); } } }
#pragma unroll
        for (int m = 0; m < 4; ++m) { float ss = 0.f;
#pragma unroll
            for (int n = 0; n < 2; ++n)
#pragma unroll
                for (int j = 0; j < 4; ++j) ss += acc[m][n][j] * acc[m][n][j];
            ss += __shfl_xor(ss, 16); ss += __shfl_xor(ss, 32);
            if (fq == 0) red[(16 * m + fr) * 8 + wave] = ss; }
        __syncthreads();
#pragma unroll
        for (int m = 0; m < 4; ++m) { const int t = 16 * m + fr; const f32x4 ra = *(const LAS f32x4*)(red + t * 8), rb = *(const LAS f32x4*)(red + t * 8 + 4);
            const float tot = ((ra.x + ra.y) + (ra.z + ra.w)) + ((rb.x + rb.y) + (rb.z + rb.w)); const float rstd = 1.0f / sqrtf(tot * (1.f / 256.f) + 1e-6f);
            const size_t row = r0 + t;
#pragma unroll
            for (int n = 0; n < 2; ++n) { const int dv = 32 * wave + 16 * n + 4 * fq; const f32x4 g = *(const f32x4*)(gn + dv); const v2u gt = *(const v2u*)(H + row * HP + C_AG + hd * 256 + dv);
                v2u w; w.x = pk2(acc[m][n][0] * rstd * g.x * bflo(gt.x), acc[m][n][1] * rstd * g.y * bfhi(gt.x)); w.y = pk2(acc[m][n][2] * rstd * g.z * bflo(gt.y), acc[m][n][3] * rstd * g.w * bfhi(gt.y));
                *(v2u*)(O + row * D + O_A + hd * 256 + dv) = w; } }
    }
}

__global__ void __launch_bounds__(NWAVES * 64, 2) fwd_kernel(Args args) {
    extern __shared__ __attribute__((aligned(16))) unsigned char lds[];
    Frame F;
    F.lds = (LAS unsigned char*)lds;
    volatile LAS unsigned* MISC = (volatile LAS unsigned*)(F.lds + MISC_OFF);
    F.G = gridDim.x; { const int bx = blockIdx.x; F.vcu = (F.G % 8 == 0) ? (bx % 8) * (F.G / 8) + bx / 8 : bx; }
    unsigned char* ws = args.ws;
    gu32* ctl = (gu32*)(ws + WS_CTL);
    for (int u = threadIdx.x; u < (LDS_BYTES - LDSCTL_OFF) / 4; u += NWAVES * 64) ((LAS unsigned*)(F.lds + LDSCTL_OFF))[u] = 0u;
    __syncthreads();
    XcdBarrier bar; bar.bar = (unsigned*)(ctl + CW_BAR); bar.x = 0; bar.st = nullptr;
    if (N_LAUNCHES == 1) bar = xcd_barrier_post((unsigned*)(ctl + CW_BAR), MISC + 8);
    const int lo = args.ph_lo, hi = args.ph_hi;
#define IN(k) (lo <= (k) && (k) < hi)
#define SEAM(k) do { if (IN(k) && IN((k) + 1)) xcd_barrier(bar); } while (0)

    if (IN(0)) { phase_convert(F, args); }
    SEAM(0);
    for (int layer = 0; layer < DEPTH; ++layer) {
        const int pb = 1 + 8 * layer;
        if (IN(pb + 0)) { phase_rmsnorm(F, args, layer); }
        SEAM(pb + 0);
        if (IN(pb + 1)) {
            pg8::Gemm g{(const bf16*)(ws + WS_XN), (const bf16*)(ws + WS_WIN + layer * (190 * MiB)), D, D};
            Sched1 S{(int)blockIdx.x, F.G};
            Epi1 E{(bf16*)(ws + WS_H), (float*)(ws + WS_LR), args.in[14] + layer * 3 * D};
            pg8::gemm_phase<Epi1, Sched1, true, true>(F.lds + RING_OFF, g, S, E);
        }
        SEAM(pb + 1);
        if (IN(pb + 2)) { phase_prep(F, args, layer); }
        SEAM(pb + 2);
        if (IN(pb + 3)) {
#if MFMA_SGU
            phase_sgu(F, args, layer);
#endif
#if MFMA_ATT
            phase_attn(F, args, layer);
#endif
#if MFMA_GLA
            phase_gla_c1(F, args, layer);
#else
            phase_mix_naive(F, args, layer);
#endif
        }
        SEAM(pb + 3);
        if (IN(pb + 4)) {
#if MFMA_GLA
            phase_gla_scan(F, args);
#endif
        }
        SEAM(pb + 4);
        if (IN(pb + 5)) {
#if MFMA_GLA
            phase_gla_c3(F, args, layer);
#else
            phase_gla_fin(F, args, layer);
#endif
        }
        SEAM(pb + 5);
        if (IN(pb + 6)) {
            pg8::Gemm g{(const bf16*)(ws + WS_XN), (const bf16*)(ws + WS_WBR + layer * (32 * MiB)), D, D};
            Sched2 S{(int)blockIdx.x, F.G};
            Epi2 E{(const bf16*)(ws + WS_H), (bf16*)(ws + WS_MG)};
            pg8::gemm_phase<Epi2, Sched2, true, true>(F.lds + RING_OFF, g, S, E);
        }
        SEAM(pb + 6);
        if (IN(pb + 7)) {
            pg8::Gemm g{(const bf16*)(ws + WS_MG), (const bf16*)(ws + WS_WOUT + layer * (32 * MiB)), D, D};
            Sched3 S{(int)blockIdx.x, F.G};
            Epi3 E{args.in[0], args.in[1], args.out, layer};
            pg8::gemm_phase<Epi3, Sched3, true, true>(F.lds + RING_OFF, g, S, E);
        }
        SEAM(pb + 7);
    }
#undef IN
#undef SEAM
}

extern "C" void kernel_launch(void* const* d_in, const int* in_sizes, int n_in, void* d_out, int out_size, void* d_ws, size_t ws_size, hipStream_t stream) {
    static int grid = 0;
    if (grid == 0) {
        if (n_in != 17 || ws_size < WS_END) { fprintf(stderr, "kernel_launch: bad inputs / workspace (%d, %zu < %zu)\n", n_in, ws_size, (size_t)WS_END); grid = -1; return; }
        int dev = 0, cus = 0;
        if (hipGetDevice(&dev) != hipSuccess || hipDeviceGetAttribute(&cus, hipDeviceAttributeMultiprocessorCount, dev) != hipSuccess) { grid = -1; return; }
        if (hipFuncSetAttribute((const void*)fwd_kernel, hipFuncAttributeMaxDynamicSharedMemorySize, LDS_BYTES) != hipSuccess) { grid = -1; return; }
        int per_cu = 0;
        (void)hipOccupancyMaxActiveBlocksPerMultiprocessor(&per_cu, (const void*)fwd_kernel, NWAVES * 64, LDS_BYTES);
        (void)hipGetLastError();
        grid = cus;
    }
    if (grid < 0) return;
    (void)hipMemsetAsync((char*)d_ws + WS_CTL, 0, CTL_ZERO_BYTES, stream);
    Args a{};
    for (int i = 0; i < 17; ++i) a.in[i] = (const float*)d_in[i];
    a.out = (float*)d_out; a.ws = (unsigned char*)d_ws;
    if (N_LAUNCHES == 1) { a.ph_lo = 0; a.ph_hi = N_PHASES; hipLaunchKernelGGL(fwd_kernel, dim3(grid), dim3(NWAVES * 64), LDS_BYTES, stream, a); }
    else for (int p = 0; p < N_PHASES; ++p) { a.ph_lo = p; a.ph_hi = p + 1; hipLaunchKernelGGL(fwd_kernel, dim3(grid), dim3(NWAVES * 64), LDS_BYTES, stream, a); }
}
```

Before: 18.60 ms.

## Fold branch gates into single-pass merge GEMM and restructure attention, prep and epilogues

The branch-merge GEMM moves from three K-segments with read-modify-write partial sums to one full-K pass. Mid-loop hooks rescale the accumulator by gate ratios at segment boundaries, so only one final gate multiply is needed. The change also specializes the input-projection epilogue per activation with nontemporal stores, and rebalances that schedule for 256 CUs. It further vectorizes the QK-norm/rope prep and weight transpose, pipelines attention K/V/Q loads across work units, and fixes the GEMM strides as compile-time constants. The gate-ratio rescaling divides by a sigmoid gate, which risks precision loss when gates are small, and a DUP_MASK repeat-for-profiling scaffold is added that is off by default.

```diff
diff --git a/kernel.hip b/kernel.hip
--- a/kernel.hip
+++ b/kernel.hip
@@ -8,8 +8,14 @@
 #ifndef MFMA_ATT
 #define MFMA_ATT 1
 #endif
+#ifndef ATT_FUSED_NORM
+#define ATT_FUSED_NORM 0
+#endif
 #ifndef MFMA_GLA
 #define MFMA_GLA 1
+#endif
+#ifndef DUP_MASK
+#define DUP_MASK 0
 #endif
 #ifndef MK_N_LAUNCHES
 #define MK_N_LAUNCHES 1
@@ -28,7 +34,7 @@
 __host__ __device__ __forceinline__ int perm32(int rho) { const int n = rho >> 4, i = rho & 15; return 8 * (i >> 2) + 4 * n + (i & 3); }
 
 struct Unit { int pm, pn, k0, nt, tag; };
-struct Gemm { const bf16_t* A; const bf16_t* Bt; int lda, ldb; };
+struct Gemm { const bf16_t* A; const bf16_t* Bt; static constexpr int lda = 4096, ldb = 4096; };
 
 __host__ __device__ __forceinline__ void static_tile(int L, int nM, int nN, int& pm, int& pn) {
     const int nwg = nM * nN; int wgid = L;
@@ -37,11 +43,14 @@
     pm = fm + ((wgid % nig) % gsz); pn = (wgid % nig) / gsz;
 }
 
-__device__ __forceinline__ unsigned cvt_pk_bf16(float lo, float hi) { unsigned r; asm volatile("v_cvt_pk_bf16_f32 %0, %1, %2" : "=v"(r) : "v"(lo), "v"(hi)); return r; }
+typedef __bf16 bf16x2v __attribute__((ext_vector_type(2)));
+typedef float f32x2v __attribute__((ext_vector_type(2)));
+__device__ __forceinline__ unsigned cvt_pk_bf16(float lo, float hi) { const f32x2v v = {lo, hi}; return __builtin_bit_cast(unsigned, __builtin_convertvector(v, bf16x2v)); }
 
 template <class Epi, class Sched, bool ALIGN_EPI, bool SP2>
 __device__ __forceinline__ void gemm_phase(PG8_LAS unsigned char* lds, const Gemm g, const Sched& S, const Epi& E) {
-    const int tid = threadIdx.x, wid = __builtin_amdgcn_readfirstlane(tid >> 6), lane = tid & 63, wr = wid >> 2, wc = wid & 3, fr = lane & 15, fq = lane >> 4;
+    int tid_ = threadIdx.x; asm volatile("" : "+v"(tid_));
+    const int tid = tid_, wid = __builtin_amdgcn_readfirstlane(tid >> 6), lane = tid & 63, wr = wid >> 2, wc = wid & 3, fr = lane & 15, fq = lane >> 4;
     unsigned voffA[2], voffB[2];
 #pragma unroll
     for (int i = 0; i < 2; ++i) { int R, C; stage_rc(tid * 16 + i * 8192, R, C); const int Rb = Epi::PERM ? ((R & ~31) + perm32(R & 31)) : R;
@@ -93,6 +102,7 @@
         const char* nA = has_next ? (const char*)g.A + ((size_t)nxt.pm * BM * g.lda + nxt.k0) * 2 : cA; const char* nB = has_next ? (const char*)g.Bt + ((size_t)nxt.pn * BM * g.ldb + nxt.k0) * 2 : cB;
         const int nt = cur.nt;
         for (int t = 0; t < nt; t += 2) {
+            if constexpr (Epi::HAS_MID) { if (t == Epi::MID0 || t == Epi::MID1) E.mid(acc, cur, t, wr, wc, fr, fq); }
             const bool last = (t == nt - 2);
             const char* a1 = cA + (size_t)(t + 1) * kstep;
             const char* a2 = last ? nA : cA + (size_t)(t + 2) * kstep; const char* b2 = last ? nB : cB + (size_t)(t + 2) * kstep;
@@ -197,10 +207,11 @@
 #define LDS_WAIT() asm volatile("s_waitcnt lgkmcnt(0)" ::: "memory")
 #define VM_WAIT() asm volatile("s_waitcnt vmcnt(0)" ::: "memory")
 __device__ __forceinline__ unsigned f2bf(float f) { unsigned u = __builtin_bit_cast(unsigned, f); return (u + 0x7fffu + ((u >> 16) & 1u)) >> 16; }
-__device__ __forceinline__ unsigned pk2(float lo, float hi) { return f2bf(lo) | (f2bf(hi) << 16); }
+__device__ __forceinline__ unsigned pk2(float lo, float hi) { return pg8::cvt_pk_bf16(lo, hi); }
 __device__ __forceinline__ float bflo(unsigned w) { return __uint_as_float(w << 16); }
 __device__ __forceinline__ float bfhi(unsigned w) { return __uint_as_float(w & 0xffff0000u); }
 __device__ __forceinline__ float bf1(bf16 v) { return __uint_as_float((unsigned)v << 16); }
+__device__ __forceinline__ void unpack8(const v4u w, float* x) { x[0] = bflo(w.x); x[1] = bfhi(w.x); x[2] = bflo(w.y); x[3] = bfhi(w.y); x[4] = bflo(w.z); x[5] = bfhi(w.z); x[6] = bflo(w.w); x[7] = bfhi(w.w); }
 __device__ __forceinline__ float sigm(float x) { return __builtin_amdgcn_rcpf(1.0f + __builtin_amdgcn_exp2f(-1.44269504089f * x)); }
 
 #define XB_TMO      128
@@ -282,10 +293,13 @@
 }
 
 __device__ __forceinline__ void transpose_item(const float* W, int Nsrc, int nsrc0, const float* kgain, bf16* WT, int K, int ndst0, int k0, LAS float* scr, int lane) {
-#pragma unroll 8
-    for (int i = 0; i < 32; ++i) { const int kk = 2 * i + (lane >> 5); float v = 0.f;
-        if (nsrc0 >= 0) { v = W[(size_t)(k0 + kk) * Nsrc + nsrc0 + (lane & 31)]; if (kgain) v *= kgain[k0 + kk]; }
-        scr[kk * 33 + (lane & 31)] = v; }
+    const int kr = lane >> 3, nq = (lane & 7) * 4;
+    f32x4 v[8];
+#pragma unroll
+    for (int i = 0; i < 8; ++i) { v[i] = (f32x4){0.f, 0.f, 0.f, 0.f};
+        if (nsrc0 >= 0) { v[i] = *(const f32x4*)(W + (size_t)(k0 + kr + 8 * i) * Nsrc + nsrc0 + nq); if (kgain) v[i] = v[i] * kgain[k0 + kr + 8 * i]; } }
+#pragma unroll
+    for (int i = 0; i < 8; ++i) { LAS float* d = scr + (kr + 8 * i) * 33 + nq; d[0] = v[i].x; d[1] = v[i].y; d[2] = v[i].z; d[3] = v[i].w; }
     LDS_WAIT(); asm volatile("" ::: "memory");
     const int c = lane & 7;
 #pragma unroll
@@ -341,9 +355,13 @@
 struct Sched1 {
     int c, G;
     __device__ __forceinline__ bool next(int i, pg8::Unit& u) const {
+        const bool hf = (c & 1) && G == 256;
+        if (hf) { if (i == 0) { u.pm = c >> 1; u.pn = 94; u.k0 = 2048; u.nt = 32; u.tag = 1; return true; } i -= 1; }
         long L = (long)i * G + c;
         if (L < 128 * 94) { pg8::static_tile((int)L, 128, 94, u.pm, u.pn); u.k0 = 0; u.nt = 64; u.tag = 0; return true; }
+        if (hf) return false;
         L -= 128 * 94;
+        if (G == 256) { if (L < 256 && !(L & 1)) { u.pm = (int)(L >> 1); u.pn = 94; u.k0 = 0; u.nt = 32; u.tag = 0; return true; } return false; }
         if (L < 256) { u.pm = (int)(L >> 1); u.pn = 94; u.k0 = (int)(L & 1) * 2048; u.nt = 32; u.tag = (int)(L & 1); return true; }
         return false;
     }
@@ -351,10 +369,8 @@
 struct Sched2 {
     int c, G;
     __device__ __forceinline__ bool next(int i, pg8::Unit& u) const {
-        const int j = i / 3, seg = i - 3 * j; const long L = (long)j * G + c;
-        if (L >= 128 * 16) return false;
-        pg8::static_tile((int)L, 128, 16, u.pm, u.pn); u.tag = seg;
-        u.k0 = seg == 0 ? 0 : (seg == 1 ? 1536 : 2560); u.nt = seg == 1 ? 16 : 24; return true;
+        const long L = (long)i * G + c; if (L >= 128 * 16) return false;
+        pg8::static_tile((int)L, 128, 16, u.pm, u.pn); u.k0 = 0; u.nt = 64; u.tag = 0; return true;
     }
 };
 struct Sched3 {
@@ -365,7 +381,7 @@
     }
 };
 struct Epi1 {
-    static constexpr bool PERM = true;
+    static constexpr bool PERM = true, HAS_MID = false; static constexpr int MID0 = -1, MID1 = -1;
     bf16* H; float* LR; const float* gbias;
     __device__ __forceinline__ void operator()(const f32x4 (&acc)[2][2][4][2], const pg8::Unit& u, int wr, int wc, int fr, int fq) const {
         using namespace pg8;
@@ -390,56 +406,86 @@
 #pragma unroll
                     for (int bj = 0; bj < 2; ++bj) { const f32x4 v0 = acc[ai][bj][m][0], v1 = acc[ai][bj][m][1];
                         u32x4 w; w.x = cvt_pk_bf16(v0[0], v0[1]); w.y = cvt_pk_bf16(v0[2], v0[3]); w.z = cvt_pk_bf16(v1[0], v1[1]); w.w = cvt_pk_bf16(v1[2], v1[3]);
-                        *(u32x4*)(rowp + bj * HALF) = w; } }
+                        __builtin_nontemporal_store(w, (u32x4*)(rowp + bj * HALF)); } }
             return;
         }
-        f32x4 bv[2][2];
-#pragma unroll
-        for (int bj = 0; bj < 2; ++bj)
-#pragma unroll
-            for (int n = 0; n < 2; ++n) bv[bj][n] = act == 3 ? *(const f32x4*)(gbias + (pn - 46) * BM + wc * 32 + 8 * fq + bj * HALF + 4 * n) : (f32x4){0.f, 0.f, 0.f, 0.f};
-#pragma unroll
-        for (int ai = 0; ai < 2; ++ai)
-#pragma unroll
-            for (int m = 0; m < 4; ++m) { bf16* rowp = H + (size_t)(row0 + ai * HALF + m * 16) * HP + col0;
-#pragma unroll
-                for (int bj = 0; bj < 2; ++bj) { float x[8];
-#pragma unroll
-                    for (int j = 0; j < 4; ++j) { x[j] = acc[ai][bj][m][0][j] + bv[bj][0][j]; x[4 + j] = acc[ai][bj][m][1][j] + bv[bj][1][j]; }
-#pragma unroll
-                    for (int j = 0; j < 8; ++j) { const float xx = x[j];
-                        const float arg = act == 2 ? 1.5957691216f * (xx + 0.044715f * xx * xx * xx) : xx;
-                        const float s = sigm(arg);
-                        x[j] = act == 3 ? s : xx * s; }
-                    u32x4 w; w.x = cvt_pk_bf16(x[0], x[1]); w.y = cvt_pk_bf16(x[2], x[3]); w.z = cvt_pk_bf16(x[4], x[5]); w.w = cvt_pk_bf16(x[6], x[7]);
-                    *(u32x4*)(rowp + bj * HALF) = w; } }
+        if (act == 3) {
+            f32x4 bv[2][2];
+#pragma unroll
+            for (int bj = 0; bj < 2; ++bj)
+#pragma unroll
+                for (int n = 0; n < 2; ++n) bv[bj][n] = *(const f32x4*)(gbias + (pn - 46) * BM + wc * 32 + 8 * fq + bj * HALF + 4 * n);
+#pragma unroll
+            for (int ai = 0; ai < 2; ++ai)
+#pragma unroll
+                for (int m = 0; m < 4; ++m) { bf16* rowp = H + (size_t)(row0 + ai * HALF + m * 16) * HP + col0;
+#pragma unroll
+                    for (int bj = 0; bj < 2; ++bj) { float x[8];
+#pragma unroll
+                        for (int j = 0; j < 4; ++j) { x[j] = sigm(acc[ai][bj][m][0][j] + bv[bj][0][j]); x[4 + j] = sigm(acc[ai][bj][m][1][j] + bv[bj][1][j]); }
+                        u32x4 w; w.x = cvt_pk_bf16(x[0], x[1]); w.y = cvt_pk_bf16(x[2], x[3]); w.z = cvt_pk_bf16(x[4], x[5]); w.w = cvt_pk_bf16(x[6], x[7]);
+                        __builtin_nontemporal_store(w, (u32x4*)(rowp + bj * HALF)); } }
+        } else if (act == 1) {
+#pragma unroll
+            for (int ai = 0; ai < 2; ++ai)
+#pragma unroll
+                for (int m = 0; m < 4; ++m) { bf16* rowp = H + (size_t)(row0 + ai * HALF + m * 16) * HP + col0;
+#pragma unroll
+                    for (int bj = 0; bj < 2; ++bj) { float x[8];
+#pragma unroll
+                        for (int j = 0; j < 4; ++j) { const float a0 = acc[ai][bj][m][0][j], a1 = acc[ai][bj][m][1][j]; x[j] = a0 * sigm(a0); x[4 + j] = a1 * sigm(a1); }
+                        u32x4 w; w.x = cvt_pk_bf16(x[0], x[1]); w.y = cvt_pk_bf16(x[2], x[3]); w.z = cvt_pk_bf16(x[4], x[5]); w.w = cvt_pk_bf16(x[6], x[7]);
+                        __builtin_nontemporal_store(w, (u32x4*)(rowp + bj * HALF)); } }
+        } else {
+#pragma unroll
+            for (int ai = 0; ai < 2; ++ai)
+#pragma unroll
+                for (int m = 0; m < 4; ++m) { bf16* rowp = H + (size_t)(row0 + ai * HALF + m * 16) * HP + col0;
+#pragma unroll
+                    for (int bj = 0; bj < 2; ++bj) { float x[8];
+#pragma unroll
+                        for (int j = 0; j < 4; ++j) { const float a0 = acc[ai][bj][m][0][j], a1 = acc[ai][bj][m][1][j];
+                            x[j] = a0 * sigm(1.5957691216f * (a0 + 0.044715f * a0 * a0 * a0)); x[4 + j] = a1 * sigm(1.5957691216f * (a1 + 0.044715f * a1 * a1 * a1)); }
+                        u32x4 w; w.x = cvt_pk_bf16(x[0], x[1]); w.y = cvt_pk_bf16(x[2], x[3]); w.z = cvt_pk_bf16(x[4], x[5]); w.w = cvt_pk_bf16(x[6], x[7]);
+                        __builtin_nontemporal_store(w, (u32x4*)(rowp + bj * HALF)); } }
+        }
     }
 };
 struct Epi2 {
-    static constexpr bool PERM = true;
+    static constexpr bool PERM = true, HAS_MID = true; static constexpr int MID0 = 24, MID1 = 40;
     const bf16* H; bf16* MG;
+    __device__ __forceinline__ void mid(f32x4 (&acc)[2][2][4][2], const pg8::Unit& u, int t, int wr, int wc, int fr, int fq) const {
+        using namespace pg8;
+        asm volatile("" : "+v"(fr), "+v"(fq));
+        const int row0 = u.pm * BM + wr * 64 + fr, col0 = u.pn * BM + wc * 32 + 8 * fq, b = t == MID0 ? 0 : 1;
+#pragma unroll
+        for (int ai = 0; ai < 2; ++ai)
+#pragma unroll
+            for (int m = 0; m < 4; ++m) { const bf16* gp = H + (size_t)(row0 + ai * HALF + m * 16) * HP + C_GM + b * D + col0;
+#pragma unroll
+                for (int bj = 0; bj < 2; ++bj) { const u32x4 ga = *(const u32x4*)(gp + bj * HALF), gb = *(const u32x4*)(gp + D + bj * HALF);
+                    float xa[8], xb[8]; unpack8(ga, xa); unpack8(gb, xb);
+#pragma unroll
+                    for (int j = 0; j < 4; ++j) { acc[ai][bj][m][0][j] *= xa[j] * __builtin_amdgcn_rcpf(xb[j]); acc[ai][bj][m][1][j] *= xa[4 + j] * __builtin_amdgcn_rcpf(xb[4 + j]); } } }
+    }
     __device__ __forceinline__ void operator()(const f32x4 (&acc)[2][2][4][2], const pg8::Unit& u, int wr, int wc, int fr, int fq) const {
         using namespace pg8;
-        const int row0 = u.pm * BM + wr * 64 + fr, col0 = u.pn * BM + wc * 32 + 8 * fq, seg = u.tag;
+        const int row0 = u.pm * BM + wr * 64 + fr, col0 = u.pn * BM + wc * 32 + 8 * fq;
 #pragma unroll
         for (int ai = 0; ai < 2; ++ai)
 #pragma unroll
             for (int m = 0; m < 4; ++m) { const size_t row = (size_t)(row0 + ai * HALF + m * 16);
-                const bf16* gp = H + row * HP + C_GM + seg * D + col0; bf16* mp = MG + row * D + col0;
+                const bf16* gp = H + row * HP + C_GM + 2 * D + col0; bf16* mp = MG + row * D + col0;
 #pragma unroll
                 for (int bj = 0; bj < 2; ++bj) { const u32x4 gw = *(const u32x4*)(gp + bj * HALF);
-                    float x[8];
-#pragma unroll
-                    for (int j = 0; j < 4; ++j) { x[j] = acc[ai][bj][m][0][j]; x[4 + j] = acc[ai][bj][m][1][j]; }
-                    x[0] *= bflo(gw.x); x[1] *= bfhi(gw.x); x[2] *= bflo(gw.y); x[3] *= bfhi(gw.y); x[4] *= bflo(gw.z); x[5] *= bfhi(gw.z); x[6] *= bflo(gw.w); x[7] *= bfhi(gw.w);
-                    if (seg > 0) { const u32x4 pw = *(const u32x4*)(mp + bj * HALF);
-                        x[0] += bflo(pw.x); x[1] += bfhi(pw.x); x[2] += bflo(pw.y); x[3] += bfhi(pw.y); x[4] += bflo(pw.z); x[5] += bfhi(pw.z); x[6] += bflo(pw.w); x[7] += bfhi(pw.w); }
-                    u32x4 w; w.x = cvt_pk_bf16(x[0], x[1]); w.y = cvt_pk_bf16(x[2], x[3]); w.z = cvt_pk_bf16(x[4], x[5]); w.w = cvt_pk_bf16(x[6], x[7]);
+                    float g[8]; unpack8(gw, g);
+                    u32x4 w; w.x = cvt_pk_bf16(acc[ai][bj][m][0][0] * g[0], acc[ai][bj][m][0][1] * g[1]); w.y = cvt_pk_bf16(acc[ai][bj][m][0][2] * g[2], acc[ai][bj][m][0][3] * g[3]);
+                    w.z = cvt_pk_bf16(acc[ai][bj][m][1][0] * g[4], acc[ai][bj][m][1][1] * g[5]); w.w = cvt_pk_bf16(acc[ai][bj][m][1][2] * g[6], acc[ai][bj][m][1][3] * g[7]);
                     *(u32x4*)(mp + bj * HALF) = w; } }
     }
 };
 struct Epi3 {
-    static constexpr bool PERM = false;
+    static constexpr bool PERM = false, HAS_MID = false; static constexpr int MID0 = -1, MID1 = -1;
     const float* xp; const float* xs; float* out; int layer;
     __device__ __forceinline__ void operator()(const f32x4 (&acc)[2][2][4][2], const pg8::Unit& u, int wr, int wc, int fr, int fq) const {
         using namespace pg8;
@@ -453,7 +499,7 @@
 #pragma unroll
                 for (int bj = 0; bj < 2; ++bj)
 #pragma unroll
-                    for (int n = 0; n < 2; ++n) { const f32x4 xv = *(const f32x4*)(xr + bj * HALF + n * 16); *(f32x4*)(op + bj * HALF + n * 16) = xv + acc[ai][bj][m][n]; } }
+                    for (int n = 0; n < 2; ++n) { const f32x4 xv = *(const f32x4*)(xr + bj * HALF + n * 16); __builtin_nontemporal_store(xv + acc[ai][bj][m][n], (f32x4*)(op + bj * HALF + n * 16)); } }
     }
 };
 
@@ -463,21 +509,53 @@
     bf16* H = (bf16*)(a.ws + WS_H);
     const float2* rt = (const float2*)(a.ws + WS_ROPE);
     const float* qg = a.in[11] + layer * 128; const float* kg = a.in[12] + layer * 128;
-    for (int it = gw; it < T * 16; it += NGW) {
-        const int row = it >> 4, h = it & 15; const bool isq = h < 12;
-        unsigned* p = (unsigned*)(H + (size_t)row * HP + (isq ? C_CQ + h * 128 : C_CK + (h - 12) * 128)) + lane;
-        const unsigned w = *p; float x0 = bflo(w), x1 = bfhi(w);
-        const float rstd = 1.0f / sqrtf(wave_sum(x0 * x0 + x1 * x1) * (1.f / 128.f) + 1e-6f);
-        const float* gn = isq ? qg : kg;
-        x0 = x0 * rstd * gn[2 * lane]; x1 = x1 * rstd * gn[2 * lane + 1];
-        const int pos = row < TP ? (row & 2047) : row - TP;
-        const float p0 = __shfl_xor(x0, 8), p1 = __shfl_xor(x1, 8);
-        if (lane < 16) { const int fi = 2 * (lane & 7); const float2 c0 = rt[pos * 16 + fi], c1 = rt[pos * 16 + fi + 1];
-            if (lane < 8) { x0 = x0 * c0.x - p0 * c0.y; x1 = x1 * c1.x - p1 * c1.y; }
-            else          { x0 = x0 * c0.x + p0 * c0.y; x1 = x1 * c1.x + p1 * c1.y; } }
-        if (isq) { x0 *= 0.08838834764831845f; x1 *= 0.08838834764831845f; }
-        *p = pk2(x0, x1);
-    }
+#if !(MFMA_ATT && ATT_FUSED_NORM)
+    {
+        const int li = lane & 15;
+        float qgv[8], kgv[8];
+#pragma unroll
+        for (int i = 0; i < 8; ++i) { qgv[i] = qg[8 * li + i]; kgv[i] = kg[8 * li + i]; }
+        v4u w[4], wn[4];
+        if (gw < T) { const v4u* p = (const v4u*)(H + (size_t)gw * HP + C_CQ) + lane;
+#pragma unroll
+            for (int j = 0; j < 4; ++j) w[j] = p[64 * j]; }
+        for (int row = gw; row < T; row += NGW) {
+            const int rn = row + NGW;
+            if (rn < T) { const v4u* p = (const v4u*)(H + (size_t)rn * HP + C_CQ) + lane;
+#pragma unroll
+                for (int j = 0; j < 4; ++j) wn[j] = p[64 * j]; }
+            const int pos = row < TP ? (row & 2047) : row - TP;
+            float cs[8], sn[8];
+            if (li < 4) { const f32x4* r4 = (const f32x4*)(rt + pos * 16 + 8 * (li & 1));
+#pragma unroll
+                for (int i = 0; i < 4; ++i) { const f32x4 t4 = r4[i]; cs[2 * i] = t4.x; sn[2 * i] = t4.y; cs[2 * i + 1] = t4.z; sn[2 * i + 1] = t4.w; } }
+            v4u* po = (v4u*)(H + (size_t)row * HP + C_CQ) + lane;
+#pragma unroll
+            for (int j = 0; j < 4; ++j) { float x[8]; unpack8(w[j], x);
+                float ss = 0.f;
+#pragma unroll
+                for (int i = 0; i < 8; ++i) ss += x[i] * x[i];
+                ss += __shfl_xor(ss, 1); ss += __shfl_xor(ss, 2); ss += __shfl_xor(ss, 4); ss += __shfl_xor(ss, 8);
+                const float rstd = 1.0f / sqrtf(ss * (1.f / 128.f) + 1e-6f);
+                const bool isq = j < 3;
+#pragma unroll
+                for (int i = 0; i < 8; ++i) x[i] = x[i] * rstd * (isq ? qgv[i] : kgv[i]);
+                float pv[8];
+#pragma unroll
+                for (int i = 0; i < 8; ++i) pv[i] = __shfl_xor(x[i], 2);
+                if (li < 4) {
+#pragma unroll
+                    for (int i = 0; i < 8; ++i) x[i] = li < 2 ? x[i] * cs[i] - pv[i] * sn[i] : x[i] * cs[i] + pv[i] * sn[i]; }
+                if (isq) {
+#pragma unroll
+                    for (int i = 0; i < 8; ++i) x[i] *= 0.08838834764831845f; }
+                v4u o; o.x = pk2(x[0], x[1]); o.y = pk2(x[2], x[3]); o.z = pk2(x[4], x[5]); o.w = pk2(x[6], x[7]);
+                po[64 * j] = o; }
+#pragma unroll
+            for (int j = 0; j < 4; ++j) w[j] = wn[j];
+        }
+    }
+#endif
 #if !MFMA_SGU
     const float* lg = a.in[7] + layer * 1024; const float* lb = a.in[8] + layer * 1024;
     for (int row = gw; row < T; row += NGW) {
@@ -504,19 +582,26 @@
         const float* up = a.in[4] + (size_t)layer * 2 * 16 * 768; const float* gb = a.in[5] + layer * 2 * 768;
         const float* LR0 = (const float*)(a.ws + WS_LR); const float* LR1 = LR0 + (size_t)T * 32;
         float* Bc = (float*)(a.ws + WS_MG);
-        for (int e = (F.vcu * NWAVES + wave) * 64 + lane; e < 512 * 1536; e += F.G * NWAVES * 64) {
-            const int chunk = e / 1536, r = e - chunk * 1536, dir = r / 768, k = r - dir * 768;
-            float upv[16];
-#pragma unroll
-            for (int j = 0; j < 16; ++j) upv[j] = up[(dir * 16 + j) * 768 + k];
-            const float bias = gb[dir * 768 + k]; float b = 0.f;
-            for (int i = 0; i < 64; ++i) { const size_t row = (size_t)chunk * 64 + (dir == 0 ? i : 63 - i);
-                const f32x4* l0 = (const f32x4*)(LR0 + row * 32 + dir * 16); const f32x4* l1 = (const f32x4*)(LR1 + row * 32 + dir * 16);
-                float z = bias;
-#pragma unroll
-                for (int j = 0; j < 4; ++j) { const f32x4 x = l0[j] + l1[j]; z += x.x * upv[4 * j] + x.y * upv[4 * j + 1] + x.z * upv[4 * j + 2] + x.w * upv[4 * j + 3]; }
-                const float ls = fminf(z, 0.f) - log1pf(expf(-fabsf(z)));
-                b += ls * (1.f / 16.f); Bc[row * 1536 + r] = b; }
+        LAS float* lrs = (LAS float*)(F.lds + RING_OFF);
+        for (int rep8 = 0; rep8 < ((DUP_MASK & 8) ? (F.G > 100 ? 2 : 1) : 1); ++rep8)
+        for (int chunk = blockIdx.x; chunk < 512; chunk += F.G) {
+            __syncthreads();
+            { const size_t o = (size_t)chunk * 2048 + tid * 4; const f32x4 x0 = *(const f32x4*)(LR0 + o), x1 = *(const f32x4*)(LR1 + o); *(LAS f32x4*)(lrs + tid * 4) = x0 + x1; }
+            __syncthreads();
+#pragma unroll 1
+            for (int rr = 0; rr < 3; ++rr) { const int r = tid + 512 * rr, dir = r >= 768 ? 1 : 0, k = r - dir * 768;
+                float upv[16];
+#pragma unroll
+                for (int j = 0; j < 16; ++j) upv[j] = up[(dir * 16 + j) * 768 + k];
+                const float bias = gb[dir * 768 + k]; float b = 0.f;
+#pragma unroll 4
+                for (int i = 0; i < 64; ++i) { const int ri = dir == 0 ? i : 63 - i; const LAS f32x4* l4 = (const LAS f32x4*)(lrs + ri * 32 + dir * 16);
+                    float z = bias;
+#pragma unroll
+                    for (int j = 0; j < 4; ++j) { const f32x4 x = l4[j]; z += x.x * upv[4 * j] + x.y * upv[4 * j + 1] + x.z * upv[4 * j + 2] + x.w * upv[4 * j + 3]; }
+                    const float ls = fminf(z, 0.f) - __logf(1.0f + __expf(-fabsf(z)));
+                    b += ls * (1.f / 16.f); Bc[((size_t)chunk * 64 + ri) * 1536 + r] = b; }
+            }
         }
     }
 #endif
@@ -647,7 +732,6 @@
 __device__ __forceinline__ bf16x8 ldsfrag(const LAS unsigned char* base, int pitch, int row0, int k0, int fr, int fq) {
     return *(const LAS bf16x8*)(base + (row0 + fr) * pitch + (k0 + 8 * fq) * 2);
 }
-__device__ __forceinline__ void unpack8(const v4u w, float* x) { x[0] = bflo(w.x); x[1] = bfhi(w.x); x[2] = bflo(w.y); x[3] = bfhi(w.y); x[4] = bflo(w.z); x[5] = bfhi(w.z); x[6] = bflo(w.w); x[7] = bfhi(w.w); }
 
 __device__ __forceinline__ void phase_sgu(Frame& F, const Args& a, int layer) {
     PHASE_IDS();
@@ -713,29 +797,93 @@
     LAS unsigned char* Pm = Vt + 128 * PIT;
     const bf16* H = (const bf16*)(a.ws + WS_H); bf16* O = (bf16*)(a.ws + WS_XN);
     const float* sink = a.in[13] + layer * 12;
-    for (int u = blockIdx.x; u < 256 * 12; u += F.G) {
-        const int qb = u / 12, hq = u - qb * 12, kvh = hq / 3;
-        const int r0 = qb * 128, s0 = r0 < TP ? (r0 & ~2047) : TP, nblk = r0 < TP ? 16 : 128, qi = (r0 - s0) >> 7;
+    const float* qg = a.in[11] + layer * 128; const float* kg = a.in[12] + layer * 128;
+    const float* rt = (const float*)(a.ws + WS_ROPE);
+    constexpr int NU = 256 * 12;
+    int u = blockIdx.x; if (u >= NU) return;
+#define ATT_DECODE(u_, qb_, hq_, r0_, s0_, nblk_, qi_) const int qb_ = (u_) / 12, hq_ = (u_) - qb_ * 12, r0_ = qb_ * 128, s0_ = r0_ < TP ? (r0_ & ~2047) : TP, nblk_ = r0_ < TP ? 16 : 128, qi_ = (r0_ - s0_) >> 7
+#define ATT_LOAD_KV(s0_, kbi_, kvh_) do { const size_t kr0_ = (size_t)((s0_) + (kbi_) * 128); \
+        const v4u* ks_ = (const v4u*)(H + (kr0_ + (tid >> 2)) * HP + C_CK + (kvh_) * 128 + (tid & 3) * 32); const v4u* vs_ = (const v4u*)(H + (kr0_ + (tid & 127)) * HP + C_CV + (kvh_) * 128 + (tid >> 7) * 32); \
+        _Pragma("unroll") for (int i_ = 0; i_ < 4; ++i_) { kraw[i_] = ks_[i_]; vraw[i_] = vs_[i_]; } } while (0)
+#define ATT_LOAD_Q(r0_, hq_) do { const bf16* qp_ = H + (size_t)((r0_) + 16 * wave + fr) * HP + C_CQ + (hq_) * 128 + 8 * fq; \
+        _Pragma("unroll") for (int i_ = 0; i_ < 4; ++i_) qraw[i_] = *(const v4u*)(qp_ + 32 * i_); } while (0)
+    v4u kraw[4], vraw[4], qraw[4];
+    int t;
+    { ATT_DECODE(u, qb, hq, r0, s0, nblk, qi); (void)nblk; t = qi == 0 ? 0 : -1; ATT_LOAD_KV(s0, qi + t, hq / 3); ATT_LOAD_Q(r0, hq); }
+    for (;;) {
+        ATT_DECODE(u, qb, hq, r0, s0, nblk, qi); const int kvh = hq / 3;
         const size_t qrow = (size_t)(r0 + 16 * wave + fr);
         bf16x8 qf[4];
-#pragma unroll
-        for (int ks = 0; ks < 4; ++ks) qf[ks] = *(const bf16x8*)(H + qrow * HP + C_CQ + hq * 128 + 32 * ks + 8 * fq);
+#if ATT_FUSED_NORM
+        { float x[4][8]; float ss = 0.f;
+#pragma unroll
+          for (int ks = 0; ks < 4; ++ks) { unpack8(qraw[ks], x[ks]);
+#pragma unroll
+              for (int j = 0; j < 8; ++j) ss += x[ks][j] * x[ks][j]; }
+          ss += __shfl_xor(ss, 16); ss += __shfl_xor(ss, 32);
+          const float rstd = 1.0f / sqrtf(ss * (1.f / 128.f) + 1e-6f);
+#pragma unroll
+          for (int ks = 0; ks < 4; ++ks) { const f32x4 g0 = *(const f32x4*)(qg + 32 * ks + 8 * fq), g1 = *(const f32x4*)(qg + 32 * ks + 8 * fq + 4);
+              x[ks][0] *= rstd * g0.x; x[ks][1] *= rstd * g0.y; x[ks][2] *= rstd * g0.z; x[ks][3] *= rstd * g0.w; x[ks][4] *= rstd * g1.x; x[ks][5] *= rstd * g1.y; x[ks][6] *= rstd * g1.z; x[ks][7] *= rstd * g1.w; }
+          { const int pos = (int)qrow - s0; const f32x4* c4 = (const f32x4*)(rt + (pos * 16 + 8 * (fq & 1)) * 2);
+#pragma unroll
+            for (int j2 = 0; j2 < 4; ++j2) { const f32x4 cs = c4[j2]; const float pa = __shfl_xor(x[0][2 * j2], 32), pb = __shfl_xor(x[0][2 * j2 + 1], 32);
+                x[0][2 * j2] = fq < 2 ? x[0][2 * j2] * cs.x - pa * cs.y : x[0][2 * j2] * cs.x + pa * cs.y;
+                x[0][2 * j2 + 1] = fq < 2 ? x[0][2 * j2 + 1] * cs.z - pb * cs.w : x[0][2 * j2 + 1] * cs.z + pb * cs.w; } }
+#pragma unroll
+          for (int ks = 0; ks < 4; ++ks) { v4u w; const float sc = 0.08838834764831845f;
+              w.x = pk2(x[ks][0] * sc, x[ks][1] * sc); w.y = pk2(x[ks][2] * sc, x[ks][3] * sc); w.z = pk2(x[ks][4] * sc, x[ks][5] * sc); w.w = pk2(x[ks][6] * sc, x[ks][7] * sc);
+              qf[ks] = __builtin_bit_cast(bf16x8, w); } }
+#else
+#pragma unroll
+        for (int ks = 0; ks < 4; ++ks) qf[ks] = __builtin_bit_cast(bf16x8, qraw[ks]);
+#endif
         float m = sink[hq], l = fq == 0 ? 1.f : 0.f;
         f32x4 Oa[8];
 #pragma unroll
         for (int n = 0; n < 8; ++n) Oa[n] = (f32x4){0.f, 0.f, 0.f, 0.f};
-        for (int t = -1; t <= 1; ++t) {
-            const int kbi = qi + t; if (kbi < 0 || kbi >= nblk) continue;
-            const size_t kr0 = (size_t)(s0 + kbi * 128);
+        int un = u, tn = t; bool more = true;
+        for (;;) {
+            const size_t kr0 = (size_t)(s0 + (qi + t) * 128);
             __syncthreads();
-            { const int key = tid >> 2, db = (tid & 3) * 32; const v4u* src = (const v4u*)(H + (kr0 + key) * HP + C_CK + kvh * 128 + db);
-#pragma unroll
-              for (int i = 0; i < 4; ++i) *(LAS v4u*)(Kt + key * PIT + (db + 8 * i) * 2) = src[i]; }
-            { const int key = tid & 127, db = (tid >> 7) * 32; const v4u* src = (const v4u*)(H + (kr0 + key) * HP + C_CV + kvh * 128 + db);
-#pragma unroll
-              for (int i = 0; i < 4; ++i) { const v4u w = src[i]; const unsigned ww[4] = {w.x, w.y, w.z, w.w};
+#if ATT_FUSED_NORM
+            { const int key = tid >> 2, dq = tid & 3, db = dq * 32; float ss = 0.f;
+#pragma unroll
+              for (int i = 0; i < 4; ++i) { float x[8]; unpack8(kraw[i], x);
+#pragma unroll
+                  for (int j = 0; j < 8; ++j) ss += x[j] * x[j]; }
+              ss += __shfl_xor(ss, 1); ss += __shfl_xor(ss, 2);
+              const float rstd = 1.0f / sqrtf(ss * (1.f / 128.f) + 1e-6f);
+              if (dq == 0) {
+                  const int pos = (int)(kr0 - s0) + key; const f32x4* c4 = (const f32x4*)(rt + pos * 32);
+#pragma unroll
+                  for (int h = 0; h < 2; ++h) { float xa[8], xb[8]; unpack8(kraw[h], xa); unpack8(kraw[h + 2], xb);
+#pragma unroll
+                      for (int j = 0; j < 8; ++j) { xa[j] *= rstd * kg[8 * h + j]; xb[j] *= rstd * kg[16 + 8 * h + j]; }
+#pragma unroll
+                      for (int j2 = 0; j2 < 4; ++j2) { const f32x4 cs = c4[4 * h + j2];
+                          const float a0 = xa[2 * j2], b0 = xb[2 * j2], a1 = xa[2 * j2 + 1], b1 = xb[2 * j2 + 1];
+                          xa[2 * j2] = a0 * cs.x - b0 * cs.y; xb[2 * j2] = b0 * cs.x + a0 * cs.y; xa[2 * j2 + 1] = a1 * cs.z - b1 * cs.w; xb[2 * j2 + 1] = b1 * cs.z + a1 * cs.w; }
+                      v4u w; w.x = pk2(xa[0], xa[1]); w.y = pk2(xa[2], xa[3]); w.z = pk2(xa[4], xa[5]); w.w = pk2(xa[6], xa[7]); *(LAS v4u*)(Kt + key * PIT + (8 * h) * 2) = w;
+                      w.x = pk2(xb[0], xb[1]); w.y = pk2(xb[2], xb[3]); w.z = pk2(xb[4], xb[5]); w.w = pk2(xb[6], xb[7]); *(LAS v4u*)(Kt + key * PIT + (16 + 8 * h) * 2) = w; }
+              } else {
+#pragma unroll
+                  for (int i = 0; i < 4; ++i) { float x[8]; unpack8(kraw[i], x);
+#pragma unroll
+                      for (int j = 0; j < 8; ++j) x[j] *= rstd * kg[db + 8 * i + j];
+                      v4u w; w.x = pk2(x[0], x[1]); w.y = pk2(x[2], x[3]); w.z = pk2(x[4], x[5]); w.w = pk2(x[6], x[7]); *(LAS v4u*)(Kt + key * PIT + (db + 8 * i) * 2) = w; } } }
+#else
+            { const int key = tid >> 2, db = (tid & 3) * 32;
+#pragma unroll
+              for (int i = 0; i < 4; ++i) *(LAS v4u*)(Kt + key * PIT + (db + 8 * i) * 2) = kraw[i]; }
+#endif
+            { const int key = tid & 127, db = (tid >> 7) * 32;
+#pragma unroll
+              for (int i = 0; i < 4; ++i) { const v4u w = vraw[i]; const unsigned ww[4] = {w.x, w.y, w.z, w.w};
 #pragma unroll
                   for (int j = 0; j < 4; ++j) { *(LAS bf16*)(Vt + (db + 8 * i + 2 * j) * PIT + key * 2) = (bf16)(ww[j] & 0xffffu); *(LAS bf16*)(Vt + (db + 8 * i + 2 * j + 1) * PIT + key * 2) = (bf16)(ww[j] >> 16); } } }
+            if (t + 1 <= 1 && qi + t + 1 < nblk) { tn = t + 1; ATT_LOAD_KV(s0, qi + tn, kvh); }
+            else { un = u + F.G; if (un < NU) { ATT_DECODE(un, qb2, hq2, r02, s02, nblk2, qi2); (void)nblk2; tn = qi2 == 0 ? 0 : -1; ATT_LOAD_KV(s02, qi2 + tn, hq2 / 3); ATT_LOAD_Q(r02, hq2); } else more = false; }
             __syncthreads();
             f32x4 S[8];
 #pragma unroll
@@ -763,6 +911,8 @@
             for (int ks = 0; ks < 4; ++ks) { const bf16x8 pf = ldsfrag(Pm, PIT, 16 * wave, 32 * ks, fr, fq);
 #pragma unroll
                 for (int n = 0; n < 8; ++n) Oa[n] = MFMA16(ldsfrag(Vt, PIT, 16 * n, 32 * ks, fr, fq), pf, Oa[n]); }
+            if (un != u || !more) break;
+            t = tn;
         }
         l += __shfl_xor(l, 16); l += __shfl_xor(l, 32);
         const float inv = 1.0f / l;
@@ -770,7 +920,12 @@
         for (int n = 0; n < 8; ++n) { const int d = hq * 128 + 16 * n + 4 * fq; const v2u gt = *(const v2u*)(H + qrow * HP + C_CG + d);
             v2u w; w.x = pk2(Oa[n][0] * inv * bflo(gt.x), Oa[n][1] * inv * bfhi(gt.x)); w.y = pk2(Oa[n][2] * inv * bflo(gt.y), Oa[n][3] * inv * bfhi(gt.y));
             *(v2u*)(O + qrow * D + O_C + d) = w; }
-    }
+        if (!more) break;
+        u = un; t = tn;
+    }
+#undef ATT_DECODE
+#undef ATT_LOAD_KV
+#undef ATT_LOAD_Q
 }
 
 __device__ __forceinline__ void phase_gla_c1(Frame& F, const Args& a, int layer) {
@@ -846,7 +1001,11 @@
     PHASE_IDS();
     bf16* STb = (bf16*)(a.ws + WS_ST); const float* DECC = (const float*)(a.ws + WS_DECC);
     const int gw = F.vcu * NWAVES + wave, NGW = F.G * NWAVES;
-    if (NGW == 2048) { if (gw < 768) gla_scan_item(gw, STb, DECC, lane); else for (int it = gw; it < 768 + 6144; it += 1280) gla_scan_item(it, STb, DECC, lane); }
+    if (F.G == 256) {
+        const int cu = blockIdx.x;
+        if (wave < 3) gla_scan_item(cu * 3 + wave, STb, DECC, lane);
+        else for (int it = 768 + cu * 5 + (wave - 3); it < 768 + 6144; it += 1280) gla_scan_item(it, STb, DECC, lane);
+    }
     else for (int it = gw; it < 768 + 6144; it += NGW) gla_scan_item(it, STb, DECC, lane);
 }
 __device__ __forceinline__ void phase_gla_c3(Frame& F, const Args& a, int layer) {
@@ -947,32 +1106,33 @@
     if (N_LAUNCHES == 1) bar = xcd_barrier_post((unsigned*)(ctl + CW_BAR), MISC + 8);
     const int lo = args.ph_lo, hi = args.ph_hi;
 #define IN(k) (lo <= (k) && (k) < hi)
+#define REPS(bit) ((DUP_MASK & (bit)) ? (hi > 16 ? 2 : 1) : 1)
 #define SEAM(k) do { if (IN(k) && IN((k) + 1)) xcd_barrier(bar); } while (0)
 
-    if (IN(0)) { phase_convert(F, args); }
+    if (IN(0)) { for (int rep = 0; rep < REPS(1); ++rep) phase_convert(F, args); }
     SEAM(0);
     for (int layer = 0; layer < DEPTH; ++layer) {
         const int pb = 1 + 8 * layer;
-        if (IN(pb + 0)) { phase_rmsnorm(F, args, layer); }
+        if (IN(pb + 0)) { for (int rep = 0; rep < REPS(2); ++rep) phase_rmsnorm(F, args, layer); }
         SEAM(pb + 0);
         if (IN(pb + 1)) {
-            pg8::Gemm g{(const bf16*)(ws + WS_XN), (const bf16*)(ws + WS_WIN + layer * (190 * MiB)), D, D};
+            pg8::Gemm g{(const bf16*)(ws + WS_XN), (const bf16*)(ws + WS_WIN + layer * (190 * MiB))};
             Sched1 S{(int)blockIdx.x, F.G};
             Epi1 E{(bf16*)(ws + WS_H), (float*)(ws + WS_LR), args.in[14] + layer * 3 * D};
-            pg8::gemm_phase<Epi1, Sched1, true, true>(F.lds + RING_OFF, g, S, E);
+            for (int rep = 0; rep < REPS(4); ++rep) pg8::gemm_phase<Epi1, Sched1, true, true>(F.lds + RING_OFF, g, S, E);
         }
         SEAM(pb + 1);
         if (IN(pb + 2)) { phase_prep(F, args, layer); }
         SEAM(pb + 2);
         if (IN(pb + 3)) {
 #if MFMA_SGU
-            phase_sgu(F, args, layer);
+            for (int rep = 0; rep < REPS(16); ++rep) phase_sgu(F, args, layer);
 #endif
 #if MFMA_ATT
-            phase_attn(F, args, layer);
+            for (int rep = 0; rep < REPS(32); ++rep) phase_attn(F, args, layer);
 #endif
 #if MFMA_GLA
-            phase_gla_c1(F, args, layer);
+            for (int rep = 0; rep < REPS(64); ++rep) phase_gla_c1(F, args, layer);
 #else
             phase_mix_naive(F, args, layer);
 #endif
@@ -986,24 +1146,24 @@
         SEAM(pb + 4);
         if (IN(pb + 5)) {
 #if MFMA_GLA
-            phase_gla_c3(F, args, layer);
+            for (int rep = 0; rep < REPS(128); ++rep) phase_gla_c3(F, args, layer);
 #else
             phase_gla_fin(F, args, layer);
 #endif
         }
         SEAM(pb + 5);
         if (IN(pb + 6)) {
-            pg8::Gemm g{(const bf16*)(ws + WS_XN), (const bf16*)(ws + WS_WBR + layer * (32 * MiB)), D, D};
+            pg8::Gemm g{(const bf16*)(ws + WS_XN), (const bf16*)(ws + WS_WBR + layer * (32 * MiB))};
             Sched2 S{(int)blockIdx.x, F.G};
             Epi2 E{(const bf16*)(ws + WS_H), (bf16*)(ws + WS_MG)};
-            pg8::gemm_phase<Epi2, Sched2, true, true>(F.lds + RING_OFF, g, S, E);
+            for (int rep = 0; rep < REPS(256); ++rep) pg8::gemm_phase<Epi2, Sched2, true, true>(F.lds + RING_OFF, g, S, E);
         }
         SEAM(pb + 6);
         if (IN(pb + 7)) {
-            pg8::Gemm g{(const bf16*)(ws + WS_MG), (const bf16*)(ws + WS_WOUT + layer * (32 * MiB)), D, D};
+            pg8::Gemm g{(const bf16*)(ws + WS_MG), (const bf16*)(ws + WS_WOUT + layer * (32 * MiB))};
             Sched3 S{(int)blockIdx.x, F.G};
             Epi3 E{args.in[0], args.in[1], args.out, layer};
-            pg8::gemm_phase<Epi3, Sched3, true, true>(F.lds + RING_OFF, g, S, E);
+            for (int rep = 0; rep < (layer == 0 ? REPS(512) : 1); ++rep) pg8::gemm_phase<Epi3, Sched3, true, true>(F.lds + RING_OFF, g, S, E);
         }
         SEAM(pb + 7);
     }
```

Measured after the change: 16.78 ms. -9.8%, faster.
